# Kernel tuning notes

Hardware: AMD Instinct MI355X
Metric: run time of the kernel (lower is better)

## Reference

```python
"""Hybrid bidirectional encoder trunk (DEPTH layers) applied to two request groups with shared weights.

Each layer: h = RMSNorm(x); z = h @ W_in (one combined projection partitioned among all mixers);
four parallel mixers on their own column groups: HGRN2 (bidirectional gated linear recurrence with
state expansion, chunkwise), short gated convolution, differential attention (QK-norm, partial rotary),
bidirectional RWKV-7 time mixing; each branch projected to D_MODEL, merged by per-channel sigmoid gates
computed from h, one output projection, residual add; then x += W2 relu(W1 RMSNorm(x))^2.
16 learned meta tokens are prepended before layer 0 and dropped from the output.

Inputs : x_prompt (BATCH, SEQ, D_MODEL), x_sample (DEC_BATCH, DEC_SEQ, D_MODEL), weights.
Outputs: (y_prompt (BATCH, SEQ, D_MODEL), y_sample (DEC_BATCH, DEC_SEQ, D_MODEL)).
"""
import math
import jax
import jax.numpy as jnp
from jax import lax
import numpy as np

D_MODEL = 1024
BATCH = 8
SEQ = 4096
DEPTH = 2
DEC_BATCH = 4
DEC_SEQ = 4096

N_META = 16
NORM_EPS = 1e-6
N_BRANCH = 4
BRANCH_WIDTH = D_MODEL // 2
D_FF = 4 * D_MODEL

HG_WIDTH = BRANCH_WIDTH
HG_HEAD_DIM = 128
HG_HEADS = HG_WIDTH // HG_HEAD_DIM
HG_CHUNK = 64
LB_FLOOR = 1e-20

SC_WIDTH = BRANCH_WIDTH
SC_KSIZE = 3

DA_HEADS = 4
DA_QK_DIM = 64
DA_V_DIM = 2 * DA_QK_DIM
DA_QK_WIDTH = DA_HEADS * 2 * DA_QK_DIM
DA_WIDTH = DA_HEADS * DA_V_DIM
ROPE_THETA = 500000.0
ROPE_DIM = DA_QK_DIM // 4
Q_BLOCK = 128
SUBLN_EPS = 1e-5

RW_WIDTH = BRANCH_WIDTH
RW_HEAD_DIM = 64
RW_HEADS = RW_WIDTH // RW_HEAD_DIM
RW_DECAY_RANK = 64
RW_ICLR_RANK = 64
RW_GATE_RANK = 128
RW_LNX_EPS = 64e-5
RW_SIZES = (RW_WIDTH, RW_WIDTH, RW_WIDTH, RW_DECAY_RANK, RW_DECAY_RANK, RW_ICLR_RANK, RW_ICLR_RANK, RW_GATE_RANK)
RW_COLS = sum(RW_SIZES)
IN_SIZES = (HG_WIDTH,) * 5 + (SC_WIDTH,) * 3 + (DA_QK_WIDTH, DA_QK_WIDTH, DA_WIDTH, RW_COLS)
N_IN = sum(IN_SIZES)


def _split(z, sizes):
    return jnp.split(z, [int(c) for c in np.cumsum(sizes)[:-1]], axis=-1)


def rms_norm(x, g, eps=NORM_EPS):
    xf = x.astype(jnp.float32)
    y = xf * lax.rsqrt(jnp.mean(xf * xf, axis=-1, keepdims=True) + eps)
    return (y * g.astype(jnp.float32)).astype(x.dtype)


def rope_partial(x, pos):
    half = ROPE_DIM // 2
    inv = ROPE_THETA ** (-jnp.arange(half, dtype=jnp.float32) / half)
    ang = pos[:, None] * inv[None, :]
    cos, sin = jnp.cos(ang), jnp.sin(ang)
    x1 = x[..., :half].astype(jnp.float32)
    x2 = x[..., half:ROPE_DIM].astype(jnp.float32)
    rot = jnp.concatenate([x1 * cos - x2 * sin, x2 * cos + x1 * sin], axis=-1).astype(x.dtype)
    return jnp.concatenate([rot, x[..., ROPE_DIM:]], axis=-1)


def centred_shift(u):
    up = jnp.pad(u, ((0, 0), (1, 1), (0, 0)))
    return 0.5 * (up[:, :-2] + up[:, 2:])


def gla_chunk_scan(q, k, logf, v):
    B, H, T, DK = q.shape
    DV = v.shape[-1]
    n = T // HG_CHUNK

    def to_chunks(a):
        return jnp.moveaxis(a.reshape(B, H, n, HG_CHUNK, a.shape[-1]), 2, 0)

    causal = jnp.tril(jnp.ones((HG_CHUNK, HG_CHUNK), dtype=bool))[:, :, None]

    def step(S, inp):
        qi, ki, gi, vi = inp
        b = jnp.cumsum(gi, axis=2)
        diff = b[:, :, :, None, :] - b[:, :, None, :, :]
        decay = jnp.where(causal, jnp.exp(jnp.where(causal, diff, 0.0)), 0.0)
        attn = jnp.einsum('bhtk,bhtsk,bhsk->bhts', qi, decay, ki)
        o = (jnp.einsum('bhts,bhsv->bhtv', attn, vi)
             + jnp.einsum('bhtk,bhkv->bhtv', qi * jnp.exp(b), S))
        b_last = b[:, :, -1:, :]
        S = (jnp.exp(b_last[:, :, 0, :, None]) * S
             + jnp.einsum('bhsk,bhsv->bhkv', ki * jnp.exp(b_last - b), vi))
        return S, o

    S0 = jnp.zeros((B, H, DK, DV), jnp.float32)
    _, o = lax.scan(step, S0, (to_chunks(q), to_chunks(k), to_chunks(logf), to_chunks(v)))
    return jnp.moveaxis(o, 0, 2).reshape(B, H, T, DV)


def hgrn2_mixer(q, f_fwd, f_bwd, i, g, lb, onorm_g):
    dt = q.dtype
    B, L, _ = q.shape
    pad = (-N_META) % HG_CHUNK

    def heads(t):
        t = jnp.pad(t.astype(jnp.float32), ((0, 0), (pad, 0), (0, 0)))
        return t.reshape(B, L + pad, HG_HEADS, HG_HEAD_DIM).transpose(0, 2, 1, 3)

    qh, vh = heads(q), heads(i)
    outs = []
    for d, f_raw in enumerate((f_fwd, f_bwd)):
        lb_d = lb[d].astype(jnp.float32)
        logf = jnp.logaddexp(jnp.log(jnp.maximum(lb_d, LB_FLOOR)),
                             jnp.log1p(-lb_d) + jax.nn.log_sigmoid(f_raw.astype(jnp.float32)))
        seqs = (qh, heads(-jnp.expm1(logf)), heads(logf), vh)
        if d == 1:
            seqs = tuple(jnp.flip(t, axis=2) for t in seqs)
        o = gla_chunk_scan(*seqs)
        if d == 1:
            o = jnp.flip(o, axis=2)
        outs.append(o)
    o = (outs[0] + outs[1]).transpose(0, 2, 1, 3)[:, pad:]
    o = rms_norm(o, onorm_g.reshape(HG_HEADS, HG_HEAD_DIM)).reshape(B, L, HG_WIDTH)
    return (o * jax.nn.silu(g.astype(jnp.float32))).astype(dt)


def shortconv_mixer(b, c, h, conv_w):
    L = h.shape[1]
    half = SC_KSIZE // 2
    u = jnp.pad(c * h, ((0, 0), (half, half), (0, 0)))
    y = u[:, 0:L] * conv_w[0]
    for j in range(1, SC_KSIZE):
        y = y + u[:, j:j + L] * conv_w[j]
    return (b * y).astype(h.dtype)


def diff_attention_mixer(q, k, v, qn_g, kn_g, lam_p, subln_g, lam_init, pos):
    dt = v.dtype
    B, L, _ = q.shape
    q = q.reshape(B, L, DA_HEADS, 2, DA_QK_DIM).transpose(0, 2, 3, 1, 4)
    k = k.reshape(B, L, DA_HEADS, 2, DA_QK_DIM).transpose(0, 2, 3, 1, 4)
    v = v.reshape(B, L, DA_HEADS, DA_V_DIM).transpose(0, 2, 1, 3)
    q = rope_partial(rms_norm(q, qn_g), pos) * (DA_QK_DIM ** -0.5)
    k = rope_partial(rms_norm(k, kn_g), pos)
    lam_p = lam_p.astype(jnp.float32)
    lam = jnp.exp(jnp.sum(lam_p[0] * lam_p[1])) - jnp.exp(jnp.sum(lam_p[2] * lam_p[3])) + lam_init
    n_blk = -(-L // Q_BLOCK)
    qp = jnp.pad(q, ((0, 0), (0, 0), (0, 0), (0, n_blk * Q_BLOCK - L), (0, 0)))
    qb = jnp.moveaxis(qp.reshape(B, DA_HEADS, 2, n_blk, Q_BLOCK, DA_QK_DIM), 3, 0)

    def block(qi):
        s = jnp.einsum('bhmqd,bhmkd->bhmqk', qi, k).astype(jnp.float32)
        p = jax.nn.softmax(s, axis=-1)
        w = p[:, :, 0] - lam * p[:, :, 1]
        return jnp.einsum('bhqk,bhkv->bhqv', w.astype(dt), v)

    o = lax.map(block, qb)
    o = jnp.moveaxis(o, 0, 2).reshape(B, DA_HEADS, n_blk * Q_BLOCK, DA_V_DIM)[:, :, :L]
    o = rms_norm(o, subln_g, SUBLN_EPS) * (1.0 - lam_init)
    return o.transpose(0, 2, 1, 3).reshape(B, L, DA_WIDTH).astype(dt)


def rwkv7_scan(r, w, k, v, kk, a):
    B, L, H, N = r.shape

    def step(S, inp):
        rt, wt, kt, vt, kkt, at = inp
        sa = jnp.einsum('bhvk,bhk->bhv', S, -kkt)
        S = (S * wt[:, :, None, :] + sa[..., None] * (kkt * at)[:, :, None, :]
             + vt[..., None] * kt[:, :, None, :])
        return S, jnp.einsum('bhvk,bhk->bhv', S, rt)

    xs = tuple(jnp.moveaxis(t, 1, 0) for t in (r, w, k, v, kk, a))
    _, o = lax.scan(step, jnp.zeros((B, H, N, N), jnp.float32), xs)
    return jnp.moveaxis(o, 0, 1)


def rwkv7_mixer(cols, mu, w0, w2, a0, a2, g2, k_k, k_a, r_k, lnx_g, lnx_b):
    dt = cols.dtype
    B, L, _ = cols.shape
    u = cols.astype(jnp.float32)
    xm = u + mu * (centred_shift(u) - u)
    r, k, v, wl_f, wl_b, al_f, al_b, gl = _split(xm, RW_SIZES)

    def heads(t):
        return t.reshape(B, L, RW_HEADS, RW_HEAD_DIM)

    kk = heads(k * k_k)
    kk = kk / jnp.maximum(jnp.sqrt(jnp.sum(kk * kk, axis=-1, keepdims=True)), 1e-12)
    rh, vh = heads(r), heads(v)
    outs, keys = [], []
    for d, (wl, al) in enumerate(((wl_f, al_f), (wl_b, al_b))):
        wlog = -jax.nn.softplus(-(w0[d] + jnp.tanh(wl) @ w2[d])) - 0.5
        decay = heads(jnp.exp(-jnp.exp(wlog)))
        a = jax.nn.sigmoid(a0[d] + al @ a2[d])
        kd = heads(k * (1.0 + (a - 1.0) * k_a))
        seqs = (rh, decay, kd, vh, kk, heads(a))
        if d == 1:
            seqs = tuple(jnp.flip(t, axis=1) for t in seqs)
        o = rwkv7_scan(*seqs)
        if d == 1:
            o = jnp.flip(o, axis=1)
        outs.append(o)
        keys.append(kd)
    o = outs[0] + outs[1]
    mean = jnp.mean(o, axis=-1, keepdims=True)
    var = jnp.mean(jnp.square(o - mean), axis=-1, keepdims=True)
    o = ((o - mean) * lax.rsqrt(var + RW_LNX_EPS)).reshape(B, L, RW_WIDTH) * lnx_g + lnx_b
    bonus = jnp.sum(rh * (keys[0] + keys[1]) * r_k, axis=-1, keepdims=True) * vh
    y = (o + bonus.reshape(B, L, RW_WIDTH)) * (jax.nn.sigmoid(gl) @ g2)
    return y.astype(dt)


def encoder_layer(x, l, p, lb, pos):
    B, L, _ = x.shape
    h = rms_norm(x, p['norm_mix_g'][l])
    z = h @ p['w_in'][l]
    hq, hf_f, hf_b, hi, hg, sb, sc, sh, dq, dk, dv, rw = _split(z, IN_SIZES)
    y_hg = hgrn2_mixer(hq, hf_f, hf_b, hi, hg, lb, p['hgrn_onorm_g'][l])
    y_sc = shortconv_mixer(sb, sc, sh, p['conv_w'][l])
    y_da = diff_attention_mixer(dq, dk, dv, p['diff_qnorm_g'][l], p['diff_knorm_g'][l],
                                p['diff_lambda'][l], p['diff_subln_g'][l],
                                0.8 - 0.6 * math.exp(-0.3 * l), pos)
    y_rw = rwkv7_mixer(rw, p['rwkv_mu'][l], p['rwkv_w0'][l], p['rwkv_w2'][l], p['rwkv_a0'][l],
                       p['rwkv_a2'][l], p['rwkv_g2'][l], p['rwkv_k_k'][l], p['rwkv_k_a'][l],
                       p['rwkv_r_k'][l], p['rwkv_lnx_g'][l], p['rwkv_lnx_b'][l])
    gates = jax.nn.sigmoid(h @ p['w_gate'][l]).reshape(B, L, N_BRANCH, D_MODEL)
    merged = gates[:, :, 0] * (y_hg @ p['branch_proj'][l, 0])
    for n, y_n in enumerate((y_sc, y_da, y_rw), start=1):
        merged = merged + gates[:, :, n] * (y_n @ p['branch_proj'][l, n])
    x = x + merged @ p['w_out'][l]
    h2 = rms_norm(x, p['norm_mlp_g'][l])
    x = x + jnp.square(jax.nn.relu(h2 @ p['mlp_w1'][l])) @ p['mlp_w2'][l]
    return x


def trunk(x, p):
    B, S, _ = x.shape
    meta = jnp.broadcast_to(p['meta_tokens'].astype(x.dtype)[None], (B, N_META, D_MODEL))
    h = jnp.concatenate([meta, x], axis=1)
    pos = jnp.arange(N_META + S, dtype=jnp.float32)
    sm = jax.nn.softmax(p['hgrn_lb_logits'].astype(jnp.float32), axis=1)
    lb = jnp.cumsum(sm, axis=1) - sm[:, :1]
    for l in range(DEPTH):
        h = encoder_layer(h, l, p, lb[:, l], pos)
    return h[:, N_META:]


def setup_inputs(seed: int = 0) -> dict:
    key = jax.random.key(seed)
    keys = jax.random.split(key, 40)
    ks = (keys[i] for i in range(40))

    def nrm(shape, scale):
        return scale * jax.random.normal(next(ks), shape, jnp.float32)

    def gain(shape):
        return 1.0 + 0.02 * jax.random.normal(next(ks), shape, jnp.float32)

    def unif(shape, lo, hi):
        return jax.random.uniform(next(ks), shape, jnp.float32, lo, hi)

    return {
        'x_prompt': nrm((BATCH, SEQ, D_MODEL), 1.0),
        'x_sample': nrm((DEC_BATCH, DEC_SEQ, D_MODEL), 1.0),
        'meta_tokens': nrm((N_META, D_MODEL), 1.0),
        'norm_mix_g': gain((DEPTH, D_MODEL)),
        'w_in': nrm((DEPTH, D_MODEL, N_IN), D_MODEL ** -0.5),
        'hgrn_lb_logits': nrm((2, DEPTH, HG_WIDTH), 0.5),
        'hgrn_onorm_g': gain((DEPTH, HG_WIDTH)),
        'conv_w': nrm((DEPTH, SC_KSIZE, SC_WIDTH), SC_KSIZE ** -0.5),
        'diff_qnorm_g': gain((DEPTH, DA_QK_DIM)),
        'diff_knorm_g': gain((DEPTH, DA_QK_DIM)),
        'diff_lambda': nrm((DEPTH, 4, DA_QK_DIM), 0.1),
        'diff_subln_g': gain((DEPTH, DA_V_DIM)),
        'rwkv_mu': unif((DEPTH, RW_COLS), 0.0, 1.0),
        'rwkv_w0': unif((DEPTH, 2, RW_WIDTH), -6.5, -1.5),
        'rwkv_w2': nrm((DEPTH, 2, RW_DECAY_RANK, RW_WIDTH), 0.1 * RW_DECAY_RANK ** -0.5),
        'rwkv_a0': nrm((DEPTH, 2, RW_WIDTH), 0.1),
        'rwkv_a2': nrm((DEPTH, 2, RW_ICLR_RANK, RW_WIDTH), RW_ICLR_RANK ** -0.5),
        'rwkv_g2': nrm((DEPTH, RW_GATE_RANK, RW_WIDTH), RW_GATE_RANK ** -0.5),
        'rwkv_k_k': 0.85 + nrm((DEPTH, RW_WIDTH), 0.02),
        'rwkv_k_a': gain((DEPTH, RW_WIDTH)),
        'rwkv_r_k': nrm((DEPTH, RW_HEADS, RW_HEAD_DIM), 0.1),
        'rwkv_lnx_g': gain((DEPTH, RW_WIDTH)),
        'rwkv_lnx_b': nrm((DEPTH, RW_WIDTH), 0.02),
        'w_gate': nrm((DEPTH, D_MODEL, N_BRANCH * D_MODEL), D_MODEL ** -0.5),
        'branch_proj': nrm((DEPTH, N_BRANCH, BRANCH_WIDTH, D_MODEL), BRANCH_WIDTH ** -0.5),
        'w_out': nrm((DEPTH, D_MODEL, D_MODEL), D_MODEL ** -0.5),
        'norm_mlp_g': gain((DEPTH, D_MODEL)),
        'mlp_w1': nrm((DEPTH, D_MODEL, D_FF), D_MODEL ** -0.5),
        'mlp_w2': nrm((DEPTH, D_FF, D_MODEL), D_FF ** -0.5),
    }


def reference(x_prompt, x_sample, meta_tokens, norm_mix_g, w_in, hgrn_lb_logits, hgrn_onorm_g,
              conv_w, diff_qnorm_g, diff_knorm_g, diff_lambda, diff_subln_g, rwkv_mu, rwkv_w0,
              rwkv_w2, rwkv_a0, rwkv_a2, rwkv_g2, rwkv_k_k, rwkv_k_a, rwkv_r_k, rwkv_lnx_g,
              rwkv_lnx_b, w_gate, branch_proj, w_out, norm_mlp_g, mlp_w1, mlp_w2):
    p = {
        'meta_tokens': meta_tokens, 'norm_mix_g': norm_mix_g, 'w_in': w_in,
        'hgrn_lb_logits': hgrn_lb_logits, 'hgrn_onorm_g': hgrn_onorm_g, 'conv_w': conv_w,
        'diff_qnorm_g': diff_qnorm_g, 'diff_knorm_g': diff_knorm_g, 'diff_lambda': diff_lambda,
        'diff_subln_g': diff_subln_g, 'rwkv_mu': rwkv_mu, 'rwkv_w0': rwkv_w0, 'rwkv_w2': rwkv_w2,
        'rwkv_a0': rwkv_a0, 'rwkv_a2': rwkv_a2, 'rwkv_g2': rwkv_g2, 'rwkv_k_k': rwkv_k_k,
        'rwkv_k_a': rwkv_k_a, 'rwkv_r_k': rwkv_r_k, 'rwkv_lnx_g': rwkv_lnx_g,
        'rwkv_lnx_b': rwkv_lnx_b, 'w_gate': w_gate, 'branch_proj': branch_proj, 'w_out': w_out,
        'norm_mlp_g': norm_mlp_g, 'mlp_w1': mlp_w1, 'mlp_w2': mlp_w2,
    }
    y_prompt = trunk(x_prompt, p)
    y_sample = trunk(x_sample, p)
    return (y_prompt, y_sample)
```

## Files before the change

kernel.hip:

```cpp
#include <hip/hip_runtime.h>
#include <hip/hip_cooperative_groups.h>
#include <cstdio>
#include <cstdint>
namespace cg = cooperative_groups;
#define PROBE 0
#define DEV __device__ __forceinline__
__device__ __forceinline__ int lsd(int x) { asm volatile("" : "+s"(x)); return x; }
__device__ __forceinline__ int launder_tid(int wv) { int l; asm volatile("v_mbcnt_lo_u32_b32 %0, -1, 0\n\tv_mbcnt_hi_u32_b32 %0, -1, %0" : "=v"(l)); return wv * 64 + l; }
namespace pg8 {
#define PG8_LAS __attribute__((address_space(3)))
typedef unsigned short bf16_t;
typedef short bf16x8 __attribute__((ext_vector_type(8)));
typedef float f32x4 __attribute__((ext_vector_type(4)));
typedef unsigned u32x4 __attribute__((ext_vector_type(4)));
constexpr int BM = 256, BK = 64, HALF = 128, HTB = HALF * BK * 2  , STAGE_BYTES = 8 * HTB, NXCD = 8, WGM = 8;

__host__ __device__ __forceinline__ int lds_byte(int r, int c) { const int st = (r >> 4) * 2 + (c >> 5), rr = r & 15, cc = c & 31, ob = rr * 64 + cc * 2; return st * 1024 + (ob ^ (((ob >> 9) & 1) << 5)); }
__host__ __device__ __forceinline__ void stage_rc(int b, int& R, int& C) { const int st = b / 1024, sb = b % 1024, swz = sb ^ (((sb >> 9) & 1) << 5); R = (st >> 1) * 16 + swz / 64; C = (st & 1) * 32 + (swz % 64) / 2; }
__host__ __device__ __forceinline__ int perm32(int rho) { const int n = rho >> 4, i = rho & 15; return 8 * (i >> 2) + 4 * n + (i & 3); }

struct Unit { int pm, pn; };
struct Gemm { const bf16_t* A; const bf16_t* Bt; int M, N, K; int pn_per_ab; size_t ab_stride; };

struct StaticOrder {
    int nM, nN, nwg, G, c;
    __host__ __device__ void init(int M, int N, int G_, int c_) { nM = M / BM; nN = N / BM; nwg = nM * nN; G = G_; c = c_; }
    __host__ __device__ bool next(int i, Unit& u) const {
        const long L = (long)i * G + c; if (L >= nwg) return false;
        int wgid = (int)L; { const int q = nwg / NXCD, r = nwg % NXCD, xcd = wgid % NXCD, off = wgid / NXCD; wgid = (xcd < r ? xcd * (q + 1) : r * (q + 1) + (xcd - r) * q) + off; }
        const int nig = WGM * nN, gid = wgid / nig, fm = gid * WGM, gsz = (nM - fm) < WGM ? (nM - fm) : WGM;
        u.pm = fm + ((wgid % nig) % gsz); u.pn = (wgid % nig) / gsz; return true;
    }
    __device__ __forceinline__ void a_ready(const Unit&) const {}
    __device__ __forceinline__ void done(const Unit&) const {}
};

typedef float f32x2cv_t __attribute__((ext_vector_type(2))); typedef __bf16 bf16x2cv_t __attribute__((ext_vector_type(2)));
__device__ __forceinline__ unsigned cvt_pk_bf16(float lo, float hi) { const f32x2cv_t v = {lo, hi}; const bf16x2cv_t b = __builtin_convertvector(v, bf16x2cv_t); return __builtin_bit_cast(unsigned, b); }
typedef float f32x2 __attribute__((ext_vector_type(2)));
__device__ __forceinline__ float sigm(float x) { return __builtin_amdgcn_rcpf(1.0f + __expf(-x)); }
template <int ACT  > struct EpiBf {
    static constexpr bool PERM = true, AFTER_DRAIN = false;
    bf16_t* O; int ldc; size_t gstride;
    __device__ __forceinline__ void operator()(const f32x4 (&acc)[2][2][4][2], const Unit& u, int wr, int wc, int fr, int fq) const {
        const int row0 = u.pm * BM + wr * 64 + fr; int colt = u.pn * BM; bf16_t* base = O; int ld = ldc;
        if (gstride) { const int t = colt >> 9; colt &= 511; base += (size_t)t * gstride; ld = 512; }
        const int col0 = colt + wc * 32 + 8 * fq;
#pragma unroll
        for (int ai = 0; ai < 2; ++ai)
#pragma unroll
            for (int m = 0; m < 4; ++m) { bf16_t* rowp = base + (size_t)(row0 + ai * HALF + m * 16) * ld + col0;
#pragma unroll
                for (int bj = 0; bj < 2; ++bj) { f32x4 v0 = acc[ai][bj][m][0], v1 = acc[ai][bj][m][1];
                    if (ACT == 1) {
#pragma unroll
                        for (int i = 0; i < 4; ++i) { float a = fmaxf(v0[i], 0.f), b = fmaxf(v1[i], 0.f); v0[i] = a * a; v1[i] = b * b; } }
                    u32x4 w; w.x = cvt_pk_bf16(v0[0], v0[1]); w.y = cvt_pk_bf16(v0[2], v0[3]); w.z = cvt_pk_bf16(v1[0], v1[1]); w.w = cvt_pk_bf16(v1[2], v1[3]);
                    *(u32x4*)(rowp + bj * HALF) = w; } }
    }
};
struct EpiLR {
    static constexpr bool PERM = true, AFTER_DRAIN = false;
    bf16_t *s0, *s1, *s2, *s3, *s4; const float* w0; const float* a0;
    __device__ __forceinline__ void operator()(const f32x4 (&acc)[2][2][4][2], const Unit& u, int wr, int wc, int fr, int fq) const {
        const int row0 = u.pm * BM + wr * 64 + fr; const int colg = u.pn * BM; const int seg = colg >> 9; const int cb = colg & 511;
        bf16_t* base = seg == 0 ? s0 : seg == 1 ? s1 : seg == 2 ? s2 : seg == 3 ? s3 : s4;
        const int col0 = cb + wc * 32 + 8 * fq;
        const float* bsrc = seg < 2 ? w0 + seg * 512 : a0 + (seg & 1) * 512;
        const float sc = seg < 2 ? 0.6065306597f : 1.0f; const float bm = seg < 4 ? 1.f : 0.f; const bool act = seg < 4;
#pragma unroll
        for (int bj = 0; bj < 2; ++bj) {
            const f32x4 b0 = *(const f32x4*)(bsrc + col0 + bj * HALF) * bm, b1 = *(const f32x4*)(bsrc + col0 + bj * HALF + 4) * bm;
#pragma unroll
            for (int ai = 0; ai < 2; ++ai)
#pragma unroll
                for (int m = 0; m < 4; ++m) { bf16_t* rowp = base + (size_t)(row0 + ai * HALF + m * 16) * 512 + col0;
                    f32x4 v0 = acc[ai][bj][m][0] + b0, v1 = acc[ai][bj][m][1] + b1;
#pragma unroll
                    for (int i = 0; i < 4; ++i) { const float g0 = sc * sigm(v0[i]), g1 = sc * sigm(v1[i]); v0[i] = act ? g0 : v0[i]; v1[i] = act ? g1 : v1[i]; }
                    u32x4 w; w.x = cvt_pk_bf16(v0[0], v0[1]); w.y = cvt_pk_bf16(v0[2], v0[3]); w.z = cvt_pk_bf16(v1[0], v1[1]); w.w = cvt_pk_bf16(v1[2], v1[3]);
                    *(u32x4*)(rowp + bj * HALF) = w; __builtin_amdgcn_sched_barrier(0); }
        }
    }
};
struct EpiGate {
    static constexpr bool PERM = true, AFTER_DRAIN = false;
    const bf16_t* Pm; bf16_t* Mg;
    __device__ __forceinline__ void operator()(const f32x4 (&acc)[2][2][4][2], const Unit& u, int wr, int wc, int fr, int fq) const {
        const int row0 = u.pm * BM + wr * 64 + fr; const int ocol = u.pn * 64 + wc * 16 + fq * 4;
#pragma unroll
        for (int ai = 0; ai < 2; ++ai)
#pragma unroll
            for (int m = 0; m < 4; ++m) { const size_t row = (size_t)(row0 + ai * HALF + m * 16);
                float s0 = 0.f, s1 = 0.f, s2 = 0.f, s3 = 0.f;
#pragma unroll
                for (int bj = 0; bj < 2; ++bj)
#pragma unroll
                    for (int n = 0; n < 2; ++n) { const int br = bj * 2 + n;
                        const uint2 pw = *(const uint2*)(Pm + row * 4096 + br * 1024 + ocol);
                        const f32x4 a = acc[ai][bj][m][n];
                        s0 += sigm(a[0]) * __uint_as_float(pw.x << 16); s1 += sigm(a[1]) * __uint_as_float(pw.x & 0xffff0000u);
                        s2 += sigm(a[2]) * __uint_as_float(pw.y << 16); s3 += sigm(a[3]) * __uint_as_float(pw.y & 0xffff0000u); }
                uint2 o; o.x = cvt_pk_bf16(s0, s1); o.y = cvt_pk_bf16(s2, s3);
                *(uint2*)(Mg + row * 1024 + ocol) = o; }
    }
};
struct EpiResid {
    static constexpr bool PERM = true, AFTER_DRAIN = false;
    const float* om; const float* mt; float* nm; float* xmb; int g; int rlim;
    __device__ __forceinline__ void operator()(const f32x4 (&acc)[2][2][4][2], const Unit& u, int wr, int wc, int fr, int fq) const {
        const int row0 = u.pm * BM + wr * 64 + fr; const int col0 = u.pn * BM + wc * 32 + 8 * fq;
#pragma unroll
        for (int ai = 0; ai < 2; ++ai)
#pragma unroll
            for (int m = 0; m < 4; ++m) { const int r = row0 + ai * HALF + m * 16;
                if (r < rlim) {
                    const int mi = r - 16384;
                    float* dmeta = xmb + (size_t)(mi < 64 ? g * 64 + mi : ((mi >> 6) - 1) * 64 + (mi & 63)) * 1024;
                    const float* src = r < 16384 ? om + (size_t)r * 1024 : (mt ? mt + (size_t)(mi & 15) * 1024 : (const float*)dmeta);
                    float* dst = r < 16384 ? nm + (size_t)r * 1024 : dmeta;
#pragma unroll
                    for (int bj = 0; bj < 2; ++bj)
#pragma unroll
                        for (int n = 0; n < 2; ++n) { const int c = col0 + bj * HALF + 4 * n;
                            const f32x4 xo = *(const f32x4*)(src + c); *(f32x4*)(dst + c) = xo + acc[ai][bj][m][n]; } } }
    }
};
template <class Epi, class Sched, bool ALIGN_EPI = false, bool SP2 = false>
__device__ __forceinline__ void gemm_phase(PG8_LAS unsigned char* lds, const Gemm g, const Sched& S, const Epi& E, int wv) {
    const int tid = launder_tid(wv), wid = __builtin_amdgcn_readfirstlane(tid >> 6), lane = tid & 63, wr = wid >> 2, wc = wid & 3, fr = lane & 15, fq = lane >> 4;
    const int K = g.K, nt = K / BK;
    unsigned voffA[2], voffB[2];
#pragma unroll
    for (int i = 0; i < 2; ++i) { int R, C; stage_rc(tid * 16 + i * 8192, R, C); const int Rb = Epi::PERM ? ((R & ~31) + perm32(R & 31)) : R;
        voffA[i] = (unsigned)(R * K + C) * 2u; voffB[i] = (unsigned)(Rb * K + C) * 2u; }
    const size_t kstep = (size_t)(BK * 2);
    const size_t hstep = (size_t)HALF * K * 2;
    const size_t tstep = 2 * hstep;
    const unsigned ldsw = (unsigned)wid * 1024u;
    const int aoff = lds_byte(wr * 64 + fr, fq * 8), boff = lds_byte(wc * 32 + fr, fq * 8);
#define PG8_SA(b, h) (((b) * 2 + (h)) * HTB)
#define PG8_SB(b, h) ((4 + (b) * 2 + (h)) * HTB)
#define PG8_STAGE(bufoff, gbase, voff) do { _Pragma("unroll") for (int _i = 0; _i < 2; ++_i) \
        __builtin_amdgcn_global_load_lds((const unsigned*)((const char*)(gbase) + (voff)[_i]), (PG8_LAS unsigned*)(lds + (bufoff) + ldsw + _i * 8192), 16, 0, 0); } while (0)
#define PG8_LDA(dst, b, h) do { _Pragma("unroll") for (int m = 0; m < 4; ++m) _Pragma("unroll") for (int k = 0; k < 2; ++k) dst[m][k] = *(const PG8_LAS bf16x8*)(lds + PG8_SA(b, h) + aoff + m * 2048 + k * 1024); } while (0)
#define PG8_LDB(dst, b, h) do { _Pragma("unroll") for (int n = 0; n < 2; ++n) _Pragma("unroll") for (int k = 0; k < 2; ++k) dst[n][k] = *(const PG8_LAS bf16x8*)(lds + PG8_SB(b, h) + boff + n * 2048 + k * 1024); } while (0)
#define PG8_MMA(ai, bj, At, Bt) do { __builtin_amdgcn_s_setprio(1); _Pragma("unroll") for (int m = 0; m < 4; ++m) _Pragma("unroll") for (int n = 0; n < 2; ++n) _Pragma("unroll") for (int k = 0; k < 2; ++k) \
        acc[ai][bj][m][n] = __builtin_amdgcn_mfma_f32_16x16x32_bf16(Bt[n][k], At[m][k], acc[ai][bj][m][n], 0, 0, 0); __builtin_amdgcn_s_setprio(0); } while (0)
#define PG8_WAIT_V(n) asm volatile("s_waitcnt vmcnt(" #n ")" ::: "memory")
#define PG8_WAIT_L(n) asm volatile("s_waitcnt lgkmcnt(" #n ")" ::: "memory")
#define PG8_BAR __builtin_amdgcn_s_barrier()
#define PG8_SCHED __builtin_amdgcn_sched_barrier(0)
    Unit cur, nxt; int ui = 0;
    if (!S.next(0, cur)) return;
    f32x4 acc[2][2][4][2];
#pragma unroll
    for (int a = 0; a < 2; ++a)
#pragma unroll
        for (int b = 0; b < 2; ++b)
#pragma unroll
            for (int m = 0; m < 4; ++m)
#pragma unroll
                for (int n = 0; n < 2; ++n) { float z_ = 0.f; asm volatile("" : "+v"(z_)); acc[a][b][m][n] = (f32x4){z_, z_, z_, z_}; }
    bf16x8 At[4][2], B0[2][2], B1[2][2];
    const char* cA = (const char*)g.A + (g.pn_per_ab ? (size_t)(cur.pn / g.pn_per_ab) * g.ab_stride : (size_t)0) + (size_t)cur.pm * tstep; const char* cB = (const char*)g.Bt + (size_t)cur.pn * tstep;
    S.a_ready(cur);
    if constexpr (SP2) {
        PG8_STAGE(PG8_SB(0, 0), cB, voffB); PG8_STAGE(PG8_SB(0, 1), cB + hstep, voffB); PG8_STAGE(PG8_SA(0, 0), cA, voffA); PG8_STAGE(PG8_SA(0, 1), cA + hstep, voffA);
        if (wr == 1) PG8_BAR;
        PG8_WAIT_V(2); PG8_BAR;
        PG8_STAGE(PG8_SB(1, 0), cB + kstep, voffB); PG8_STAGE(PG8_SA(1, 0), cA + kstep, voffA); PG8_STAGE(PG8_SB(1, 1), cB + hstep + kstep, voffB);
        PG8_WAIT_V(6); PG8_BAR;
    } else {
        PG8_STAGE(PG8_SB(0, 0), cB, voffB); PG8_STAGE(PG8_SA(0, 0), cA, voffA); PG8_STAGE(PG8_SB(0, 1), cB + hstep, voffB); PG8_STAGE(PG8_SA(0, 1), cA + hstep, voffA);
        if (wr == 1) PG8_BAR;
        PG8_WAIT_V(4); PG8_BAR;
        PG8_STAGE(PG8_SB(1, 0), cB + kstep, voffB); PG8_STAGE(PG8_SA(1, 0), cA + kstep, voffA); PG8_STAGE(PG8_SB(1, 1), cB + hstep + kstep, voffB);
        PG8_WAIT_V(6); PG8_BAR;
    }
    for (;;) {
        const bool has_next = S.next(ui + 1, nxt);
        const char* nA = has_next ? (const char*)g.A + (g.pn_per_ab ? (size_t)(nxt.pn / g.pn_per_ab) * g.ab_stride : (size_t)0) + (size_t)nxt.pm * tstep : cA; const char* nB = has_next ? (const char*)g.Bt + (size_t)nxt.pn * tstep : cB;
#pragma unroll 1
        for (int t = 0; t < nt; t += 2) {
            const bool last = (t == nt - 2);
            const char* a1 = cA + (size_t)(t + 1) * kstep;
            const char* a2 = last ? nA : cA + (size_t)(t + 2) * kstep; const char* b2 = last ? nB : cB + (size_t)(t + 2) * kstep;
            const char* a3 = a2 + kstep; const char* b3 = b2 + kstep;
            if (last && has_next) S.a_ready(nxt);
            if constexpr (SP2) {
            PG8_LDB(B0, 0, 0); PG8_LDB(B1, 0, 1); PG8_SCHED; PG8_LDA(At, 0, 0); PG8_STAGE(PG8_SA(1, 1), a1 + hstep, voffA);
            PG8_WAIT_V(8); PG8_WAIT_L(0); PG8_BAR; PG8_MMA(0, 0, At, B0); PG8_MMA(0, 1, At, B1); PG8_BAR; PG8_SCHED;
            PG8_LDA(At, 0, 1); PG8_STAGE(PG8_SB(0, 0), b2, voffB); PG8_STAGE(PG8_SB(0, 1), b2 + hstep, voffB); PG8_STAGE(PG8_SA(0, 0), a2, voffA);
            PG8_WAIT_V(8); PG8_WAIT_L(0); PG8_BAR; PG8_MMA(1, 0, At, B0); PG8_MMA(1, 1, At, B1); PG8_BAR; PG8_SCHED;
            PG8_LDB(B0, 1, 0); PG8_LDB(B1, 1, 1); PG8_SCHED; PG8_LDA(At, 1, 0); PG8_STAGE(PG8_SA(0, 1), a2 + hstep, voffA);
            PG8_WAIT_V(8); PG8_WAIT_L(0); PG8_BAR; PG8_MMA(0, 0, At, B0); PG8_MMA(0, 1, At, B1); PG8_BAR; PG8_SCHED;
            PG8_LDA(At, 1, 1); PG8_STAGE(PG8_SB(1, 0), b3, voffB); PG8_STAGE(PG8_SB(1, 1), b3 + hstep, voffB); PG8_STAGE(PG8_SA(1, 0), a3, voffA);
            PG8_WAIT_V(8); PG8_WAIT_L(0); PG8_BAR; PG8_MMA(1, 0, At, B0); PG8_MMA(1, 1, At, B1); PG8_BAR; PG8_SCHED;
            } else {
            PG8_LDB(B0, 0, 0); PG8_SCHED; PG8_LDA(At, 0, 0); PG8_STAGE(PG8_SA(1, 1), a1 + hstep, voffA);
            PG8_WAIT_L(8); PG8_BAR; PG8_WAIT_L(0); PG8_MMA(0, 0, At, B0); PG8_BAR; PG8_SCHED;
            PG8_LDB(B1, 0, 1); PG8_STAGE(PG8_SB(0, 0), b2, voffB);
            PG8_BAR; PG8_WAIT_L(0); PG8_MMA(0, 1, At, B1); PG8_BAR;
            PG8_LDA(At, 0, 1); PG8_STAGE(PG8_SA(0, 0), a2, voffA);
            PG8_BAR; PG8_WAIT_L(0); PG8_MMA(1, 0, At, B0); PG8_BAR; PG8_SCHED;
            PG8_STAGE(PG8_SB(0, 1), b2 + hstep, voffB);
            PG8_WAIT_V(6); PG8_BAR; PG8_MMA(1, 1, At, B1); PG8_BAR;
            PG8_LDB(B0, 1, 0); PG8_SCHED; PG8_LDA(At, 1, 0); PG8_STAGE(PG8_SA(0, 1), a2 + hstep, voffA);
            PG8_WAIT_L(8); PG8_BAR; PG8_WAIT_L(0); PG8_MMA(0, 0, At, B0); PG8_BAR; PG8_SCHED;
            PG8_LDB(B1, 1, 1); PG8_STAGE(PG8_SB(1, 0), b3, voffB);
            PG8_BAR; PG8_WAIT_L(0); PG8_MMA(0, 1, At, B1); PG8_BAR;
            PG8_LDA(At, 1, 1); PG8_STAGE(PG8_SA(1, 0), a3, voffA);
            PG8_BAR; PG8_WAIT_L(0); PG8_MMA(1, 0, At, B0); PG8_BAR; PG8_SCHED;
            PG8_STAGE(PG8_SB(1, 1), b3 + hstep, voffB);
            PG8_WAIT_V(6); PG8_BAR; PG8_MMA(1, 1, At, B1); PG8_BAR;
            }
        }
        if constexpr (ALIGN_EPI) { if (wr == 0) PG8_BAR; }
        if constexpr (!Epi::AFTER_DRAIN) { E(acc, cur, wr, wc, fr, fq); S.done(cur); }
        if (!has_next) break;
#pragma unroll
        for (int a = 0; a < 2; ++a)
#pragma unroll
            for (int b = 0; b < 2; ++b)
#pragma unroll
                for (int m = 0; m < 4; ++m)
#pragma unroll
                    for (int n = 0; n < 2; ++n) { float z_ = 0.f; asm volatile("" : "+v"(z_)); acc[a][b][m][n] = (f32x4){z_, z_, z_, z_}; }
        cur = nxt; cA = nA; cB = nB; ++ui;
        if constexpr (ALIGN_EPI) { if (wr == 1) PG8_BAR; }
    }
    PG8_WAIT_V(0);
    if constexpr (!ALIGN_EPI) { if (wr == 0) PG8_BAR; }
    PG8_BAR;
    if constexpr (Epi::AFTER_DRAIN) { E.fused(acc, cur, wr, wc, fr, fq, lds, wid, lane); S.done(cur); }
#undef PG8_SA
#undef PG8_SB
#undef PG8_STAGE
#undef PG8_LDA
#undef PG8_LDB
#undef PG8_MMA
#undef PG8_WAIT_V
#undef PG8_WAIT_L
#undef PG8_BAR
#undef PG8_SCHED
}
}
typedef unsigned short bf16_t;
typedef short bf16x8 __attribute__((ext_vector_type(8)));
typedef float f32x4 __attribute__((ext_vector_type(4)));
typedef float f32x16 __attribute__((ext_vector_type(16)));
constexpr int LSEQ = 4112, TREAL = 16384, TG = 16448, TGP = 16640, NGRP = 3;
constexpr size_t SLOT_E = (size_t)TGP * 512;
constexpr size_t SLOT_B = SLOT_E * 2;
constexpr size_t MiB = 1u << 20;
constexpr size_t WS_XMETA = 1 * MiB, WS_DECAY = 2 * MiB, WS_SIDE = 3 * MiB + 512 * 1024, WS_W = 5 * MiB, WS_SLOTS = 53 * MiB;
constexpr size_t WS_NEED = 512 * MiB;
static_assert(WS_SLOTS + 25 * SLOT_B + (size_t)(16448 - 11408) * 8960 <= 512 * MiB, "record tail fits the workspace");
constexpr size_t WO_IN = 0, WO_G = 7864320, WO_BP = 12058624, WO_OUT = 14155776, WO_1 = 15204352, WO_2 = 19398656, WO_LR = 23592960;
constexpr int LDS_BYTES = 140 * 1024;
enum { I_XP = 0, I_XS, I_META, I_NMIX, I_WIN, I_LBL, I_ONORM, I_CONV, I_QN, I_KN, I_LAM, I_SUBLN, I_MU, I_W0, I_W2, I_A0, I_A2, I_G2, I_KK, I_KA, I_RK, I_LNG, I_LNB, I_WG, I_BP, I_WOUT, I_NMLP, I_W1, I_W2M };
struct Params { const float* in[29]; float* out; unsigned char* ws; };
typedef const __attribute__((address_space(4))) Params* KParamsPtr;
DEV KParamsPtr kparams() { KParamsPtr p = (KParamsPtr)__builtin_amdgcn_kernarg_segment_ptr(); asm volatile("" : "+s"(p)); return p; }
DEV Params load_params() { KParamsPtr p = kparams(); Params r;
#pragma unroll
    for (int i = 0; i < 29; ++i) r.in[i] = p->in[i];
    r.out = p->out; r.ws = p->ws; return r; }
DEV unsigned zero_u() { unsigned z = 0u; asm volatile("" : "+v"(z)); return z; }

#define ROWPRO const int tid_ = launder_tid(wv); const int lane = tid_ & 63; const int gw = bid * 8 + __builtin_amdgcn_readfirstlane(tid_ >> 6); const int ngw = nb * 8;
DEV float bf2f(unsigned short u) { return __uint_as_float((unsigned)u << 16); }
DEV unsigned pk2(float lo, float hi) { return pg8::cvt_pk_bf16(lo, hi); }
DEV void unpack8(const uint4 w, float* f) {
    f[0] = __uint_as_float(w.x << 16); f[1] = __uint_as_float(w.x & 0xffff0000u); f[2] = __uint_as_float(w.y << 16); f[3] = __uint_as_float(w.y & 0xffff0000u);
    f[4] = __uint_as_float(w.z << 16); f[5] = __uint_as_float(w.z & 0xffff0000u); f[6] = __uint_as_float(w.w << 16); f[7] = __uint_as_float(w.w & 0xffff0000u); }
DEV uint4 pack8(const float* f) { uint4 o; o.x = pk2(f[0], f[1]); o.y = pk2(f[2], f[3]); o.z = pk2(f[4], f[5]); o.w = pk2(f[6], f[7]); return o; }
DEV bf16_t* slotp(const Params& P, int s) { return (bf16_t*)(P.ws + WS_SLOTS + (size_t)s * SLOT_B); }
DEV int row_of(int sl, int p) { return p >= 16 ? sl * 4096 + p - 16 : TREAL + sl * 16 + p; }
DEV void pos_of(int r, int& sl, int& p) { if (r < TREAL) { sl = r >> 12; p = (r & 4095) + 16; } else { const int m = r - TREAL; sl = m >> 4; p = m & 15; } }
DEV float wave_sum(float v) {
#pragma unroll
    for (int o = 1; o < 64; o <<= 1) v += __shfl_xor(v, o);
    return v; }
DEV float red8(float v) { v += __shfl_xor(v, 1); v += __shfl_xor(v, 2); v += __shfl_xor(v, 4); return v; }
DEV f32x4 mfma16(bf16x8 a, bf16x8 b, f32x4 c) { return __builtin_amdgcn_mfma_f32_16x16x32_bf16(a, b, c, 0, 0, 0); }
DEV f32x16 mfma32(bf16x8 a, bf16x8 b, f32x16 c) { return __builtin_amdgcn_mfma_f32_32x32x16_bf16(a, b, c, 0, 0, 0); }
DEV const float* x_in_row(const Params& P, int g, int r) {
    if (r < TREAL) return (g < 2 ? P.in[I_XP] + (size_t)g * TREAL * 1024 : P.in[I_XS]) + (size_t)r * 1024;
    return P.in[I_META] + (size_t)((r - TREAL) & 15) * 1024; }
DEV float* x_cur_row(const Params& P, int g, int r) {
    if (r < TREAL) return P.out + ((size_t)g * TREAL + r) * 1024;
    const int m = r - TREAL;
    return (float*)(P.ws + WS_XMETA) + (size_t)(m < 64 ? g * 64 + m : ((m >> 6) - 1) * 64 + (m & 63)) * 1024; }

DEV int gate_row(int n) { const int br = n >> 10, c = n & 1023, pn = c >> 6, oc = c & 63, wc = oc >> 4, fq = (oc >> 2) & 3, i = oc & 3; return pn * 256 + (br >> 1) * 128 + wc * 32 + fq * 8 + (br & 1) * 4 + i; }
template <int MODE> DEV void wt_items(const float* __restrict__ W, int K, int N, bf16_t* WT, int row_off, float* scr, int gw, int ngw, int lane) {
    const int nblk = N >> 5, items = (K >> 6) * nblk;
    for (int it = gw; it < items; it += ngw) {
        const int kb = it / nblk, nbk = it - kb * nblk, k0 = 64 * kb, n0 = 32 * nbk;
#pragma unroll 8
        for (int i = 0; i < 32; ++i) { const int kk = 2 * i + (lane >> 5); scr[kk * 33 + (lane & 31)] = W[(size_t)(k0 + kk) * N + n0 + (lane & 31)]; }
        asm volatile("s_waitcnt lgkmcnt(0)" ::: "memory");
        const int c = lane & 7;
#pragma unroll
        for (int j = 0; j < 4; ++j) { const int n = (lane >> 3) + 8 * j; const float* sp = scr + (8 * c) * 33 + n;
            uint4 o; o.x = pk2(sp[0 * 33], sp[1 * 33]); o.y = pk2(sp[2 * 33], sp[3 * 33]); o.z = pk2(sp[4 * 33], sp[5 * 33]); o.w = pk2(sp[6 * 33], sp[7 * 33]);
            const int dr = MODE == 1 ? gate_row(n0 + n) : n0 + n + row_off;
            *(uint4*)(WT + (size_t)dr * K + k0 + 8 * c) = o; }
        asm volatile("s_waitcnt lgkmcnt(0)" ::: "memory");
    }
}
DEV void phase_weights(const Params& P0, int layer, unsigned char* lds, int bid, int nb, int wv) {
    Params P = load_params(); asm volatile("" : "+s"(P.ws));
    const int tid = launder_tid(wv), lane = tid & 63, w = __builtin_amdgcn_readfirstlane(tid >> 6);
    const int gtid = bid * 512 + tid, gth = nb * 512, gw = bid * 8 + w, ngw = nb * 8;
    float* scr = (float*)(lds + w * 8448);
    bf16_t* W = (bf16_t*)(P.ws + WS_W);
    wt_items<0>(P.in[I_WIN] + (size_t)layer * 1024 * 7552, 1024, 7552, W + WO_IN, 0, scr, gw, ngw, lane);
    for (int it = gtid; it < 128 * 128; it += gth) { const unsigned z = zero_u(); *(uint4*)(W + WO_IN + (size_t)7552 * 1024 + (size_t)it * 8) = make_uint4(z, z, z, z); }
    wt_items<1>(P.in[I_WG] + (size_t)layer * 1024 * 4096, 1024, 4096, W + WO_G, 0, scr, gw, ngw, lane);
    for (int n = 0; n < 4; ++n) wt_items<0>(P.in[I_BP] + (size_t)(layer * 4 + n) * 512 * 1024, 512, 1024, W + WO_BP, n * 1024, scr, gw, ngw, lane);
    wt_items<0>(P.in[I_WOUT] + (size_t)layer * 1024 * 1024, 1024, 1024, W + WO_OUT, 0, scr, gw, ngw, lane);
    wt_items<0>(P.in[I_W1] + (size_t)layer * 1024 * 4096, 1024, 4096, W + WO_1, 0, scr, gw, ngw, lane);
    wt_items<0>(P.in[I_W2M] + (size_t)layer * 4096 * 1024, 4096, 1024, W + WO_2, 0, scr, gw, ngw, lane);
    for (int it = gtid; it < 2560 * 48; it += gth) {
        const int row = it / 48, k8 = it - row * 48, seg = row >> 9, c = row & 511, k0 = k8 * 8;
        float v[8];
#pragma unroll
        for (int j = 0; j < 8; ++j) { const int k = k0 + j; float x = 0.f;
            if (seg == 0) { if (k < 64) x = P.in[I_W2][((size_t)(layer * 2 + 0) * 64 + k) * 512 + c]; }
            else if (seg == 1) { if (k >= 64 && k < 128) x = P.in[I_W2][((size_t)(layer * 2 + 1) * 64 + (k - 64)) * 512 + c]; }
            else if (seg == 2) { if (k >= 128 && k < 192) x = P.in[I_A2][((size_t)(layer * 2 + 0) * 64 + (k - 128)) * 512 + c]; }
            else if (seg == 3) { if (k >= 192 && k < 256) x = P.in[I_A2][((size_t)(layer * 2 + 1) * 64 + (k - 192)) * 512 + c]; }
            else { if (k >= 256) x = P.in[I_G2][((size_t)layer * 128 + (k - 256)) * 512 + c]; }
            v[j] = x; }
        *(uint4*)(W + WO_LR + (size_t)row * 384 + k0) = pack8(v);
    }
}

DEV void phase_rmsnorm(const Params& P0, int g, bool src_in, int gain_idx, int layer, int nrows, int nvalid, int bid, int nb, int wv) {
    Params P = load_params(); asm volatile("" : "+s"(P.ws));
    ROWPRO
    const float* gain = P.in[gain_idx] + layer * 1024;
    bf16_t* H = slotp(P, 0);
    for (int r = gw; r < nrows; r += ngw) {
        uint2* o8 = (uint2*)(H + (size_t)r * 1024) + lane;
        if (r >= nvalid) {
#pragma unroll
            for (int j = 0; j < 4; ++j) { const unsigned z = zero_u(); o8[64 * j] = make_uint2(z, z); }
            continue; }
        const f32x4* xr = (const f32x4*)(src_in ? x_in_row(P, g, r) : (const float*)x_cur_row(P, g, r)) + lane;
        f32x4 v[4]; float s = 0.f;
#pragma unroll
        for (int j = 0; j < 4; ++j) { v[j] = xr[64 * j]; s += (v[j].x * v[j].x + v[j].y * v[j].y) + (v[j].z * v[j].z + v[j].w * v[j].w); }
        const float rs = rsqrtf(wave_sum(s) * (1.f / 1024.f) + 1e-6f);
#pragma unroll
        for (int j = 0; j < 4; ++j) { const f32x4 gg = *((const f32x4*)gain + lane + 64 * j);
            o8[64 * j] = make_uint2(pk2(v[j].x * rs * gg.x, v[j].y * rs * gg.y), pk2(v[j].z * rs * gg.z, v[j].w * rs * gg.w)); }
    }
}
DEV void phase_da_prep(const Params& P0, int layer, int bid, int nb, int wv) {
    Params P = load_params(); asm volatile("" : "+s"(P.ws));
    ROWPRO
    const float inv8[8] = {1.0f, 0.19392274474868576f, 0.03760603093086393f, 0.007292664737217109f, 0.001414213562373095f, 0.0002742481756762073f, 5.318295896944988e-05f, 1.031338537721246e-05f};
    const int d0 = (lane & 7) * 8;
    float gq[8], gk[8];
#pragma unroll
    for (int j = 0; j < 8; ++j) { gq[j] = P.in[I_QN][layer * 64 + d0 + j]; gk[j] = P.in[I_KN][layer * 64 + d0 + j]; }
    for (int r = gw; r < TG; r += ngw) {
        int sl, p; pos_of(r, sl, p);
        float cs[8], sn[8];
#pragma unroll
        for (int j = 0; j < 8; ++j) { const float ang = (float)p * inv8[j]; double a = (double)ang; a -= 6.283185307179586 * __builtin_rint(a * 0.15915494309189535); const float rr = (float)a; cs[j] = __cosf(rr); sn[j] = __sinf(rr); }
#pragma unroll
        for (int which = 0; which < 2; ++which) {
            uint4* ptr = (uint4*)(slotp(P, 10 + which) + (size_t)r * 512) + lane;
            float f[8]; unpack8(*ptr, f);
            float ss = 0.f;
#pragma unroll
            for (int j = 0; j < 8; ++j) ss += f[j] * f[j];
            ss = red8(ss);
            const float rs = rsqrtf(ss * (1.f / 64.f) + 1e-6f);
#pragma unroll
            for (int j = 0; j < 8; ++j) f[j] = f[j] * rs * (which == 0 ? gq[j] : gk[j]);
#pragma unroll
            for (int j = 0; j < 8; ++j) { const float pr = __shfl_xor(f[j], 1);
                if ((lane & 7) == 0) f[j] = f[j] * cs[j] - pr * sn[j];
                else if ((lane & 7) == 1) f[j] = f[j] * cs[j] + pr * sn[j]; }
            if (which == 0) {
#pragma unroll
                for (int j = 0; j < 8; ++j) f[j] *= 0.18033688011112042f; }
            *ptr = pack8(f);
        }
    }
}
DEV void phase_conv(const Params& P0, int layer, int bid, int nb, int wv) {
    Params P = load_params(); asm volatile("" : "+s"(P.ws));
    ROWPRO
    const int c0 = lane * 8;
    float w0[8], w1[8], w2[8];
#pragma unroll
    for (int j = 0; j < 8; ++j) { w0[j] = P.in[I_CONV][(layer * 3 + 0) * 512 + c0 + j]; w1[j] = P.in[I_CONV][(layer * 3 + 1) * 512 + c0 + j]; w2[j] = P.in[I_CONV][(layer * 3 + 2) * 512 + c0 + j]; }
    const bf16_t* SB = slotp(P, 7); const bf16_t* SC = slotp(P, 8); const bf16_t* SH = slotp(P, 9); bf16_t* Y = slotp(P, 3);
    for (int r = gw; r < TG; r += ngw) {
        int sl, p; pos_of(r, sl, p);
        float acc[8], a[8], b[8];
        unpack8(*((const uint4*)(SC + (size_t)r * 512) + lane), a); unpack8(*((const uint4*)(SH + (size_t)r * 512) + lane), b);
#pragma unroll
        for (int j = 0; j < 8; ++j) acc[j] = a[j] * b[j] * w1[j];
        if (p > 0) { const int rp = row_of(sl, p - 1);
            unpack8(*((const uint4*)(SC + (size_t)rp * 512) + lane), a); unpack8(*((const uint4*)(SH + (size_t)rp * 512) + lane), b);
#pragma unroll
            for (int j = 0; j < 8; ++j) acc[j] += a[j] * b[j] * w0[j]; }
        if (p < LSEQ - 1) { const int rn = row_of(sl, p + 1);
            unpack8(*((const uint4*)(SC + (size_t)rn * 512) + lane), a); unpack8(*((const uint4*)(SH + (size_t)rn * 512) + lane), b);
#pragma unroll
            for (int j = 0; j < 8; ++j) acc[j] += a[j] * b[j] * w2[j]; }
        unpack8(*((const uint4*)(SB + (size_t)r * 512) + lane), a);
#pragma unroll
        for (int j = 0; j < 8; ++j) acc[j] *= a[j];
        *((uint4*)(Y + (size_t)r * 512) + lane) = pack8(acc);
    }
}
DEV void phase_rw_prep(const Params& P0, int layer, int bid, int nb, int wv) {
    Params P = load_params(); asm volatile("" : "+s"(P.ws));
    ROWPRO
    const float* mu = P.in[I_MU] + (size_t)layer * 1920;
    for (int r = gw; r < TG; r += ngw) {
        int sl, p; pos_of(r, sl, p);
        const int rp = p > 0 ? row_of(sl, p - 1) : -1, rn = p < LSEQ - 1 ? row_of(sl, p + 1) : -1;
#pragma unroll
        for (int grp = 0; grp < 4; ++grp) {
            if (grp == 3 && lane >= 48) break;
            const int c0 = (grp < 3 ? grp * 512 : 1536) + lane * 8;
            const bf16_t* src = slotp(P, 13 + (c0 >> 9)) + (c0 & 511);
            float u[8], up[8], un[8], xm[8];
            unpack8(*(const uint4*)(src + (size_t)r * 512), u);
            if (rp >= 0) unpack8(*(const uint4*)(src + (size_t)rp * 512), up); else {
#pragma unroll
                for (int j = 0; j < 8; ++j) up[j] = 0.f; }
            if (rn >= 0) unpack8(*(const uint4*)(src + (size_t)rn * 512), un); else {
#pragma unroll
                for (int j = 0; j < 8; ++j) un[j] = 0.f; }
#pragma unroll
            for (int j = 0; j < 8; ++j) xm[j] = u[j] + mu[c0 + j] * (0.5f * (up[j] + un[j]) - u[j]);
            if (grp < 3) {
                *((uint4*)(slotp(P, 17 + grp) + (size_t)r * 512) + lane) = pack8(xm);
                if (grp == 1) {
                    float kk[8], ss = 0.f;
#pragma unroll
                    for (int j = 0; j < 8; ++j) { kk[j] = xm[j] * P.in[I_KK][layer * 512 + c0 - 512 + j]; ss += kk[j] * kk[j]; }
                    ss = red8(ss);
                    const float inv = 1.0f / fmaxf(sqrtf(ss), 1e-12f);
#pragma unroll
                    for (int j = 0; j < 8; ++j) kk[j] *= inv;
                    *((uint4*)(slotp(P, 20) + (size_t)r * 512) + lane) = pack8(kk); }
            } else {
                const int a0 = lane * 8;
                float o[8];
#pragma unroll
                for (int j = 0; j < 8; ++j) { const float x = xm[j];
                    if (a0 < 128) { const float e = __expf(2.f * x); o[j] = 1.f - 2.f / (e + 1.f); }
                    else if (a0 < 256) o[j] = x;
                    else o[j] = 1.f / (1.f + __expf(-x)); }
                *((uint4*)(slotp(P, 21) + (size_t)r * 384) + lane) = pack8(o);
            }
        }
    }
    for (int r = TG + gw; r < TGP; r += ngw) if (lane < 48) { const unsigned z = zero_u(); *((uint4*)(slotp(P, 21) + (size_t)r * 384) + lane) = make_uint4(z, z, z, z); }
}
DEV void phase_rw_post(const Params& P0, int layer, int g, int nrows, int bid, int nb, int wv) {
    Params P = load_params(); asm volatile("" : "+s"(P.ws));
    ROWPRO
    const int c0 = lane * 8;
    float ka[8], rk[8], lg[8], lb[8];
#pragma unroll
    for (int j = 0; j < 8; ++j) { ka[j] = P.in[I_KA][layer * 512 + c0 + j]; rk[j] = P.in[I_RK][layer * 512 + c0 + j]; lg[j] = P.in[I_LNG][layer * 512 + c0 + j]; lb[j] = P.in[I_LNB][layer * 512 + c0 + j]; }
    for (int r = gw; r < nrows; r += ngw) {
        float of[8], ob[8], o[8];
        unpack8(*((const uint4*)(slotp(P, 15) + (size_t)r * 512) + lane), of); unpack8(*((const uint4*)(slotp(P, 16) + (size_t)r * 512) + lane), ob);
        float s = 0.f;
#pragma unroll
        for (int j = 0; j < 8; ++j) { o[j] = of[j] + ob[j]; s += o[j]; }
        const float mean = red8(s) * (1.f / 64.f);
        float q = 0.f;
#pragma unroll
        for (int j = 0; j < 8; ++j) { o[j] -= mean; q += o[j] * o[j]; }
        const float rs = rsqrtf(red8(q) * (1.f / 64.f) + 64e-5f);
        float rr[8], kk[8], vv[8], af[8], ab[8], gg[8];
        unpack8(*((const uint4*)(slotp(P, 17) + (size_t)r * 512) + lane), rr); unpack8(*((const uint4*)(slotp(P, 18) + (size_t)r * 512) + lane), kk);
        unpack8(*((const uint4*)(slotp(P, 19) + (size_t)r * 512) + lane), vv); unpack8(*((const uint4*)(slotp(P, 24) + (size_t)r * 512) + lane), af);
        unpack8(*((const uint4*)(slotp(P, 13) + (size_t)r * 512) + lane), ab); unpack8(*((const uint4*)(slotp(P, 14) + (size_t)r * 512) + lane), gg);
        float bs = 0.f;
#pragma unroll
        for (int j = 0; j < 8; ++j) { const float kd = kk[j] * (2.f + (af[j] + ab[j] - 2.f) * ka[j]); bs += rr[j] * kd * rk[j]; }
        bs = red8(bs);
        float y[8];
#pragma unroll
        for (int j = 0; j < 8; ++j) y[j] = (o[j] * rs * lg[j] + lb[j] + bs * vv[j]) * gg[j];
        const uint4 yv = pack8(y);
        *((uint4*)(slotp(P, 5) + (size_t)r * 512) + lane) = yv;
        if (layer == 0 && g < 2 && r >= TREAL) {
            bf16_t* sd = (bf16_t*)(P.ws + WS_SIDE) + (size_t)g * 4 * 64 * 512 + (size_t)(r - TREAL) * 512;
#pragma unroll
            for (int k = 0; k < 3; ++k) *((uint4*)(sd + (size_t)k * 64 * 512) + lane) = *((const uint4*)(slotp(P, 2 + k) + (size_t)r * 512) + lane);
            *((uint4*)(sd + (size_t)3 * 64 * 512) + lane) = yv; }
    }
    if (layer == 0 && g == 2) {
        for (int m2 = gw; m2 < 128; m2 += ngw) { const bf16_t* sd = (const bf16_t*)(P.ws + WS_SIDE) + (size_t)(m2 >> 6) * 4 * 64 * 512 + (size_t)(m2 & 63) * 512;
#pragma unroll
            for (int k = 0; k < 4; ++k) *((uint4*)(slotp(P, 2 + k) + (size_t)(TG + m2) * 512) + lane) = *((const uint4*)(sd + (size_t)k * 64 * 512) + lane); }
    }
}
DEV void hg_gate(float x, float lbv, float& lg, float& kk) {
    const float e = __expf(-fabsf(x)); const float sp = 1.f / (1.f + e);
    const float s = x >= 0.f ? sp : e * sp, s1 = x >= 0.f ? e * sp : sp;
    const float f = fmaxf(lbv, 1e-20f) + (1.f - lbv) * s;
    lg = __logf(f); kk = (1.f - lbv) * s1; }
DEV float hg_lb(const Params& P, int layer, int dir, int col) {
    if (layer == 0) return 0.f;
    const float a = P.in[I_LBL][(dir * 2 + 0) * 512 + col], b = P.in[I_LBL][(dir * 2 + 1) * 512 + col];
    return 1.f / (1.f + __expf(a - b)); }
DEV int hg_row(int sl, int c, int j, bool& valid) { if (c == 0) { valid = j < 16; return TREAL + sl * 16 + j; } valid = true; return sl * 4096 + (c - 1) * 64 + j; }
DEV void hg_cumsum(float* Lb, float* Bt, float* Seg, int dir, int tid) {
    const int ch = tid & 127, seg = tid >> 7;
    float v[16];
#pragma unroll
    for (int i = 0; i < 16; ++i) v[i] = Lb[(seg * 16 + i) * 128 + ch];
    if (dir == 0) {
#pragma unroll
        for (int i = 1; i < 16; ++i) v[i] += v[i - 1];
        Seg[seg * 128 + ch] = v[15];
    } else {
#pragma unroll
        for (int i = 14; i >= 0; --i) v[i] += v[i + 1];
        Seg[seg * 128 + ch] = v[0];
    }
    __syncthreads();
    const float s0 = Seg[ch], s1 = Seg[128 + ch], s2 = Seg[256 + ch], s3 = Seg[384 + ch];
    float off;
    if (dir == 0) off = seg == 0 ? 0.f : seg == 1 ? s0 : seg == 2 ? s0 + s1 : s0 + s1 + s2;
    else off = seg == 3 ? 0.f : seg == 2 ? s3 : seg == 1 ? s3 + s2 : s3 + s2 + s1;
#pragma unroll
    for (int i = 0; i < 16; ++i) Lb[(seg * 16 + i) * 128 + ch] = v[i] + off;
    if (seg == 0) Bt[ch] = (s0 + s1) + (s2 + s3);
}
DEV void phase_hg1(const Params& P0, int layer, unsigned char* lds, int bid, int nb, int wv) {
    Params P = load_params(); asm volatile("" : "+s"(P.ws));
    float* Lb = (float*)lds; bf16_t* KlT = (bf16_t*)(lds + 32768); bf16_t* VT = (bf16_t*)(lds + 32768 + 18432); float* Bt = (float*)(lds + 69632); float* Seg = (float*)(lds + 70656);
    float* X = (float*)slotp(P, 17); float* DC = (float*)(P.ws + WS_DECAY);
    const int tid = launder_tid(wv), lane = tid & 63, w = __builtin_amdgcn_readfirstlane(tid >> 6), j = tid >> 3, c0 = (tid & 7) * 16, l15 = lane & 15, quad = lane >> 4;
    for (int unit = bid; unit < 32 * 65; unit += nb) {
        const int chain = unit / 65, c = unit - chain * 65, sl = chain >> 3, head = (chain >> 1) & 3, dir = chain & 1;
        bool valid; const int r = hg_row(sl, c, j, valid);
        float lg[16], kk[16]; uint4 vv[2] = {make_uint4(0, 0, 0, 0), make_uint4(0, 0, 0, 0)};
        if (valid) {
            float fr[16];
            const uint4* fp = (const uint4*)(slotp(P, 3 + dir) + (size_t)r * 512 + head * 128 + c0);
            unpack8(fp[0], fr); unpack8(fp[1], fr + 8);
            const uint4* vp = (const uint4*)(slotp(P, 5) + (size_t)r * 512 + head * 128 + c0); vv[0] = vp[0]; vv[1] = vp[1];
#pragma unroll
            for (int e = 0; e < 16; ++e) hg_gate(fr[e], hg_lb(P, layer, dir, head * 128 + c0 + e), lg[e], kk[e]);
        } else {
#pragma unroll
            for (int e = 0; e < 16; ++e) { lg[e] = 0.f; kk[e] = 0.f; } }
#pragma unroll
        for (int e = 0; e < 16; e += 4) *(f32x4*)(Lb + j * 128 + c0 + e) = (f32x4){lg[e], lg[e + 1], lg[e + 2], lg[e + 3]};
        __syncthreads();
        hg_cumsum(Lb, Bt, Seg, dir, tid);
        __syncthreads();
        float vf[16]; unpack8(vv[0], vf); unpack8(vv[1], vf + 8);
#pragma unroll
        for (int e = 0; e < 16; ++e) { const float kl = kk[e] * __expf(Bt[c0 + e] - Lb[j * 128 + c0 + e]);
            KlT[(c0 + e) * 72 + j] = (bf16_t)(pk2(kl, 0.f) & 0xffffu); VT[(c0 + e) * 72 + j] = (bf16_t)(__float_as_uint(vf[e]) >> 16); }
        if (tid < 128) DC[(size_t)(chain * 65 + c) * 128 + tid] = __expf(Bt[tid]);
        __syncthreads();
        f32x4 acc[8];
#pragma unroll
        for (int ct = 0; ct < 8; ++ct) acc[ct] = (f32x4){0.f, 0.f, 0.f, 0.f};
#pragma unroll
        for (int ks = 0; ks < 2; ++ks) { const bf16x8 a = *(const bf16x8*)(VT + (w * 16 + l15) * 72 + ks * 32 + quad * 8);
#pragma unroll
            for (int ct = 0; ct < 8; ++ct) { const bf16x8 b = *(const bf16x8*)(KlT + (ct * 16 + l15) * 72 + ks * 32 + quad * 8); acc[ct] = mfma16(a, b, acc[ct]); } }
        float* xo = X + (size_t)(chain * 65 + c) * 16384;
#pragma unroll
        for (int ct = 0; ct < 8; ++ct)
#pragma unroll
            for (int jj = 0; jj < 4; ++jj) xo[(w * 16 + quad * 4 + jj) * 128 + ct * 16 + l15] = acc[ct][jj];
        __syncthreads();
    }
}
DEV void phase_hg2(const Params& P0, int bid, int nb, int wv) {
    Params P = load_params(); asm volatile("" : "+s"(P.ws));
    const int gtid = bid * 512 + launder_tid(wv), gth = nb * 512;
    f32x4* X = (f32x4*)slotp(P, 17); const f32x4* DC = (const f32x4*)(P.ws + WS_DECAY);
    for (int e = gtid; e < 32 * 4096; e += gth) {
        const int chain = e >> 12, e4 = e & 4095, dir = chain & 1;
        f32x4 S = (f32x4){0.f, 0.f, 0.f, 0.f};
#pragma unroll 5
        for (int step = 0; step < 65; ++step) { const int c = dir ? 64 - step : step;
            const size_t idx = (size_t)(chain * 65 + c) * 4096 + e4;
            const f32x4 kv = X[idx]; const f32x4 dc = DC[(size_t)(chain * 65 + c) * 32 + (e4 & 31)];
            X[idx] = S; S = dc * S + kv; }
    }
}
DEV void phase_hg3(const Params& P0, int layer, unsigned char* lds, int bid, int nb, int wv) {
    Params P = load_params(); asm volatile("" : "+s"(P.ws));
    float* Lb = (float*)lds; bf16_t* Qs = (bf16_t*)(lds + 32768); bf16_t* Ks = (bf16_t*)(lds + 50176); bf16_t* Am = (bf16_t*)(lds + 67584);
    bf16_t* VT = (bf16_t*)(lds + 76800); bf16_t* Sb = (bf16_t*)(lds + 95232); float* Bt = (float*)(lds + 130048); float* Seg = (float*)(lds + 132096); float* Ost = (float*)lds;
    const float* X = (const float*)slotp(P, 17);
    const int tid = launder_tid(wv), lane = tid & 63, w = __builtin_amdgcn_readfirstlane(tid >> 6), j = tid >> 3, c0 = (tid & 7) * 16, l15 = lane & 15, quad = lane >> 4;
    const int tt = w >> 1, st0 = (w & 1) * 2, vt0 = (w & 1) * 4;
    const int cfirst = layer == 0 ? 0 : 1;
    const int ncb = 65 - cfirst;
    for (int unit = bid; unit < 16 * ncb; unit += nb) {
        const int sh = unit / ncb, c = unit - sh * ncb + cfirst, sl = sh >> 2, head = sh & 3;
        bool valid; const int r = hg_row(sl, c, j, valid);
        float q[16]; uint4 gv[2] = {make_uint4(0, 0, 0, 0), make_uint4(0, 0, 0, 0)};
        if (valid) {
            const uint4* qp = (const uint4*)(slotp(P, 2) + (size_t)r * 512 + head * 128 + c0); unpack8(qp[0], q); unpack8(qp[1], q + 8);
            const uint4* vp = (const uint4*)(slotp(P, 5) + (size_t)r * 512 + head * 128 + c0); float vf[16]; unpack8(vp[0], vf); unpack8(vp[1], vf + 8);
#pragma unroll
            for (int e = 0; e < 16; ++e) VT[(c0 + e) * 72 + j] = (bf16_t)(__float_as_uint(vf[e]) >> 16);
            const uint4* gp = (const uint4*)(slotp(P, 6) + (size_t)r * 512 + head * 128 + c0); gv[0] = gp[0]; gv[1] = gp[1];
        } else {
#pragma unroll
            for (int e = 0; e < 16; ++e) { q[e] = 0.f; VT[(c0 + e) * 72 + j] = 0; } }
        f32x4 accA[2], accO[4];
#pragma unroll
        for (int i = 0; i < 2; ++i) accA[i] = (f32x4){0.f, 0.f, 0.f, 0.f};
#pragma unroll
        for (int i = 0; i < 4; ++i) accO[i] = (f32x4){0.f, 0.f, 0.f, 0.f};
#pragma unroll 1
        for (int dir = 0; dir < 2; ++dir) {
            float lg[16], kk[16];
            if (valid) { float fr[16];
                const uint4* fp = (const uint4*)(slotp(P, 3 + dir) + (size_t)r * 512 + head * 128 + c0); unpack8(fp[0], fr); unpack8(fp[1], fr + 8);
#pragma unroll
                for (int e = 0; e < 16; ++e) hg_gate(fr[e], hg_lb(P, layer, dir, head * 128 + c0 + e), lg[e], kk[e]);
            } else {
#pragma unroll
                for (int e = 0; e < 16; ++e) { lg[e] = 0.f; kk[e] = 0.f; } }
#pragma unroll
            for (int e = 0; e < 16; e += 4) *(f32x4*)(Lb + j * 128 + c0 + e) = (f32x4){lg[e], lg[e + 1], lg[e + 2], lg[e + 3]};
            __syncthreads();
            hg_cumsum(Lb, Bt, Seg, dir, tid);
            __syncthreads();
            {
                float qs[16], ks[16];
#pragma unroll
                for (int e = 0; e < 16; ++e) { const float b = Lb[j * 128 + c0 + e], rf = Lb[32 * 128 + c0 + e]; qs[e] = q[e] * __expf(b - rf); ks[e] = kk[e] * __expf(rf - b); }
                *(uint4*)(Qs + j * 136 + c0) = pack8(qs); *(uint4*)(Qs + j * 136 + c0 + 8) = pack8(qs + 8);
                *(uint4*)(Ks + j * 136 + c0) = pack8(ks); *(uint4*)(Ks + j * 136 + c0 + 8) = pack8(ks + 8);
            }
            {
                const int chain = sl * 8 + head * 2 + dir; const f32x4* xs = (const f32x4*)(X + (size_t)(chain * 65 + c) * 16384 + (size_t)(tid >> 2) * 128 + (tid & 3) * 32);
#pragma unroll
                for (int i = 0; i < 4; ++i) { const f32x4 a = xs[2 * i], b = xs[2 * i + 1]; uint4 o; o.x = pk2(a[0], a[1]); o.y = pk2(a[2], a[3]); o.z = pk2(b[0], b[1]); o.w = pk2(b[2], b[3]);
                    *(uint4*)(Sb + (tid >> 2) * 136 + (tid & 3) * 32 + i * 8) = o; }
            }
            __syncthreads();
            {
                f32x4 t0 = (f32x4){0.f, 0.f, 0.f, 0.f}, t1 = t0;
#pragma unroll
                for (int k4 = 0; k4 < 4; ++k4) { const bf16x8 a = *(const bf16x8*)(Qs + (tt * 16 + l15) * 136 + k4 * 32 + quad * 8);
                    const bf16x8 b0 = *(const bf16x8*)(Ks + ((st0 + 0) * 16 + l15) * 136 + k4 * 32 + quad * 8); const bf16x8 b1 = *(const bf16x8*)(Ks + ((st0 + 1) * 16 + l15) * 136 + k4 * 32 + quad * 8);
                    t0 = mfma16(a, b0, t0); t1 = mfma16(a, b1, t1); }
#pragma unroll
                for (int jj = 0; jj < 4; ++jj) { const int t = tt * 16 + quad * 4 + jj, s0 = (st0 + 0) * 16 + l15, s1 = (st0 + 1) * 16 + l15;
                    const bool k0 = dir == 0 ? s0 <= t : s0 >= t, k1 = dir == 0 ? s1 <= t : s1 >= t;
                    accA[0][jj] += k0 ? t0[jj] : 0.f; accA[1][jj] += k1 ? t1[jj] : 0.f; }
            }
            __syncthreads();
            {   float qg[16];
#pragma unroll
                for (int e = 0; e < 16; ++e) qg[e] = q[e] * __expf(Lb[j * 128 + c0 + e]);
                *(uint4*)(Qs + j * 136 + c0) = pack8(qg); *(uint4*)(Qs + j * 136 + c0 + 8) = pack8(qg + 8); }
            __syncthreads();
#pragma unroll
            for (int k4 = 0; k4 < 4; ++k4) { const bf16x8 a = *(const bf16x8*)(Qs + (tt * 16 + l15) * 136 + k4 * 32 + quad * 8);
#pragma unroll
                for (int v4 = 0; v4 < 4; ++v4) { const bf16x8 b = *(const bf16x8*)(Sb + ((vt0 + v4) * 16 + l15) * 136 + k4 * 32 + quad * 8); accO[v4] = mfma16(a, b, accO[v4]); } }
            __syncthreads();
        }
#pragma unroll
        for (int s2 = 0; s2 < 2; ++s2)
#pragma unroll
            for (int jj = 0; jj < 4; ++jj) Am[(tt * 16 + quad * 4 + jj) * 72 + (st0 + s2) * 16 + l15] = (bf16_t)(pk2(accA[s2][jj], 0.f) & 0xffffu);
        __syncthreads();
#pragma unroll
        for (int ks = 0; ks < 2; ++ks) { const bf16x8 a = *(const bf16x8*)(Am + (tt * 16 + l15) * 72 + ks * 32 + quad * 8);
#pragma unroll
            for (int v4 = 0; v4 < 4; ++v4) { const bf16x8 b = *(const bf16x8*)(VT + ((vt0 + v4) * 16 + l15) * 72 + ks * 32 + quad * 8); accO[v4] = mfma16(a, b, accO[v4]); } }
#pragma unroll
        for (int v4 = 0; v4 < 4; ++v4)
#pragma unroll
            for (int jj = 0; jj < 4; ++jj) Ost[(tt * 16 + quad * 4 + jj) * 132 + (vt0 + v4) * 16 + l15] = accO[v4][jj];
        __syncthreads();
        {   float o[16], ss = 0.f;
#pragma unroll
            for (int e = 0; e < 16; ++e) { o[e] = Ost[j * 132 + c0 + e]; ss += o[e] * o[e]; }
            ss = red8(ss);
            const float rs = rsqrtf(ss * (1.f / 128.f) + 1e-6f);
            float gf[16]; unpack8(gv[0], gf); unpack8(gv[1], gf + 8);
#pragma unroll
            for (int e = 0; e < 16; ++e) { const float gg = gf[e]; o[e] = o[e] * rs * P.in[I_ONORM][layer * 512 + head * 128 + c0 + e] * (gg / (1.f + __expf(-gg))); }
            if (valid) { uint4* yp = (uint4*)(slotp(P, 2) + (size_t)r * 512 + head * 128 + c0); yp[0] = pack8(o); yp[1] = pack8(o + 8); }
        }
        __syncthreads();
    }
}
DEV void phase_vtrans(const Params& P0, unsigned char* lds, int bid, int nb, int wv) {
    Params P = load_params(); asm volatile("" : "+s"(P.ws));
    bf16_t* T = (bf16_t*)lds;
    const bf16_t* V = slotp(P, 12); bf16_t* VTg = slotp(P, 6);
    const int tid = launder_tid(wv);
    for (int unit = bid; unit < 4 * 65 * 8; unit += nb) {
        const int sl = unit / 520, rem = unit - sl * 520, pt = rem >> 3, vdt = rem & 7;
        { const int tok = tid >> 3, c8 = (tid & 7) * 8, p = pt * 64 + tok;
          uint4 v = make_uint4(0, 0, 0, 0);
          if (p < LSEQ) v = *(const uint4*)(V + (size_t)row_of(sl, p) * 512 + vdt * 64 + c8);
          *(uint4*)(T + tok * 72 + c8) = v; }
        __syncthreads();
        { const int vd = tid >> 3, t8 = (tid & 7) * 8;
          unsigned short e[8];
#pragma unroll
          for (int i = 0; i < 8; ++i) { const int pp = t8 + i; const int sp = (pp & ~12) | (((pp >> 2) & 1) << 3) | (((pp >> 3) & 1) << 2); e[i] = T[sp * 72 + vd]; }
          uint4 o; o.x = e[0] | ((unsigned)e[1] << 16); o.y = e[2] | ((unsigned)e[3] << 16); o.z = e[4] | ((unsigned)e[5] << 16); o.w = e[6] | ((unsigned)e[7] << 16);
          *(uint4*)(VTg + (size_t)(sl * 512 + vdt * 64 + vd) * 4160 + pt * 64 + t8) = o; }
        __syncthreads();
    }
}
DEV int crow(int r, int hi) { return (r & 3) + 8 * (r >> 2) + 4 * hi; }
typedef unsigned u32x4_t __attribute__((ext_vector_type(4)));
struct AttnStage { u32x4_t k0, k1, v0, v1; };
DEV void attn_stage_load(const Params& P, int sl, int head, int kt, int tid, AttnStage& st) {
    const bf16_t* Kg = slotp(P, 11); const bf16_t* VTg = slotp(P, 6);
    { const int ci = tid, krow = ci >> 4, kc = ci & 15; const int p = kt * 64 + krow; const int r = p < LSEQ ? row_of(sl, p) : 0; st.k0 = *(const u32x4_t*)(Kg + (size_t)r * 512 + head * 128 + kc * 8); }
    { const int ci = tid + 512, krow = ci >> 4, kc = ci & 15; const int p = kt * 64 + krow; const int r = p < LSEQ ? row_of(sl, p) : 0; st.k1 = *(const u32x4_t*)(Kg + (size_t)r * 512 + head * 128 + kc * 8); }
    { const int vi = tid, vrow = vi >> 3, vc = vi & 7; st.v0 = *(const u32x4_t*)(VTg + (size_t)(sl * 512 + head * 128 + vrow) * 4160 + kt * 64 + vc * 8); }
    { const int vi = tid + 512, vrow = vi >> 3, vc = vi & 7; st.v1 = *(const u32x4_t*)(VTg + (size_t)(sl * 512 + head * 128 + vrow) * 4160 + kt * 64 + vc * 8); }
}
DEV void attn_stage_store(unsigned char* buf, int tid, const AttnStage& st) {
    bf16_t* Kt = (bf16_t*)buf; bf16_t* Vt = (bf16_t*)(buf + 17408);
    { const int ci = tid, krow = ci >> 4, kc = ci & 15; *(u32x4_t*)(Kt + krow * 136 + kc * 8) = st.k0; }
    { const int ci = tid + 512, krow = ci >> 4, kc = ci & 15; *(u32x4_t*)(Kt + krow * 136 + kc * 8) = st.k1; }
    { const int vi = tid, vrow = vi >> 3, vc = vi & 7; *(u32x4_t*)(Vt + vrow * 72 + vc * 8) = st.v0; }
    { const int vi = tid + 512, vrow = vi >> 3, vc = vi & 7; *(u32x4_t*)(Vt + vrow * 72 + vc * 8) = st.v1; }
}
DEV void phase_attn(const Params& P0, int layer, unsigned char* lds, int ufirst, int ustride, int wv) {
    Params P = load_params(); asm volatile("" : "+s"(P.ws));
    const int tid = launder_tid(wv), lane = tid & 63, w = __builtin_amdgcn_readfirstlane(tid >> 6), map = w >> 2, qsub = w & 3, qi = lane & 31, hi = lane >> 5;
    const float lam_init = layer == 0 ? 0.2f : 0.35550906759096934f;
    float lam;
    { const float* lp = P.in[I_LAM] + (size_t)layer * 256; float s1 = 0.f, s2 = 0.f;
      for (int i = 0; i < 64; ++i) { s1 += lp[i] * lp[64 + i]; s2 += lp[128 + i] * lp[192 + i]; }
      lam = __expf(s1) - __expf(s2) + lam_init; }
    const int nqb = layer == 0 ? 33 : 32;
    float* Ex = (float*)lds;
    for (int unit = ufirst; unit < 16 * nqb; unit += ustride) {
        const int sh = unit / nqb, qb = unit - sh * nqb, sl = sh >> 2, head = sh & 3;
        const int qrow0 = qb < 32 ? sl * 4096 + qb * 128 : TREAL + sl * 16; const int nvalid = qb < 32 ? 128 : 16;
        bf16x8 Qf[4];
        { const bf16_t* qp = slotp(P, 10) + (size_t)(qrow0 + qsub * 32 + qi) * 512 + head * 128 + map * 64 + hi * 8;
#pragma unroll
          for (int ds = 0; ds < 4; ++ds) Qf[ds] = *(const bf16x8*)(qp + ds * 16); }
        AttnStage st;
        attn_stage_load(P, sl, head, 0, tid, st); attn_stage_store(lds, tid, st); attn_stage_load(P, sl, head, 1, tid, st);
        __syncthreads();
        f32x16 O[4];
#pragma unroll
        for (int v = 0; v < 4; ++v)
#pragma unroll
            for (int r = 0; r < 16; ++r) O[v][r] = 0.f;
        float m_run = -INFINITY, l_run = 0.f;
#pragma unroll 1
        for (int kt = 0; kt < 65; ++kt) {
            if (kt + 1 < 65) attn_stage_store(lds + ((kt + 1) & 1) * 35840, tid, st);
            if (kt + 2 < 65) attn_stage_load(P, sl, head, kt + 2, tid, st);
            const unsigned char* buf = lds + (kt & 1) * 35840;
            const bf16_t* Kb = (const bf16_t*)buf; const bf16_t* Vb = (const bf16_t*)(buf + 17408);
            f32x16 S0, S1;
#pragma unroll
            for (int r = 0; r < 16; ++r) { S0[r] = 0.f; S1[r] = 0.f; }
#pragma unroll
            for (int ds = 0; ds < 4; ++ds) {
                const bf16x8 a0 = *(const bf16x8*)(Kb + qi * 136 + map * 64 + ds * 16 + hi * 8);
                const bf16x8 a1 = *(const bf16x8*)(Kb + (32 + qi) * 136 + map * 64 + ds * 16 + hi * 8);
                S0 = mfma32(a0, Qf[ds], S0); S1 = mfma32(a1, Qf[ds], S1); }
            if (kt == 64) {
#pragma unroll
                for (int r = 0; r < 16; ++r) { if (crow(r, hi) >= 16) S0[r] = -INFINITY; S1[r] = -INFINITY; } }
            float mx = -INFINITY;
#pragma unroll
            for (int r = 0; r < 16; ++r) mx = fmaxf(mx, fmaxf(S0[r], S1[r]));
            { const auto sw = __builtin_amdgcn_permlane32_swap(__float_as_uint(mx), __float_as_uint(mx), false, false); mx = fmaxf(__uint_as_float(sw[0]), __uint_as_float(sw[1])); }
            const float m_new = fmaxf(m_run, mx); const float alpha = __builtin_amdgcn_exp2f(m_run - m_new); m_run = m_new;
            float ps = 0.f;
#pragma unroll
            for (int r = 0; r < 16; ++r) { S0[r] = __builtin_amdgcn_exp2f(S0[r] - m_new); S1[r] = __builtin_amdgcn_exp2f(S1[r] - m_new); ps += S0[r] + S1[r]; }
            l_run = l_run * alpha + ps;
            if (__builtin_amdgcn_ballot_w64(alpha != 1.0f) != 0ull) {
#pragma unroll
                for (int v = 0; v < 4; ++v)
#pragma unroll
                    for (int r = 0; r < 16; ++r) O[v][r] *= alpha; }
            bf16x8 pf[2][2];
#pragma unroll
            for (int half = 0; half < 2; ++half) {
                uint4 a, b;
                a.x = pk2(S0[half * 8 + 0], S0[half * 8 + 1]); a.y = pk2(S0[half * 8 + 2], S0[half * 8 + 3]); a.z = pk2(S0[half * 8 + 4], S0[half * 8 + 5]); a.w = pk2(S0[half * 8 + 6], S0[half * 8 + 7]);
                b.x = pk2(S1[half * 8 + 0], S1[half * 8 + 1]); b.y = pk2(S1[half * 8 + 2], S1[half * 8 + 3]); b.z = pk2(S1[half * 8 + 4], S1[half * 8 + 5]); b.w = pk2(S1[half * 8 + 6], S1[half * 8 + 7]);
                pf[0][half] = __builtin_bit_cast(bf16x8, a); pf[1][half] = __builtin_bit_cast(bf16x8, b); }
#pragma unroll
            for (int v = 0; v < 4; ++v)
#pragma unroll
                for (int sub = 0; sub < 2; ++sub)
#pragma unroll
                    for (int half = 0; half < 2; ++half) {
                        const bf16x8 av = *(const bf16x8*)(Vb + (v * 32 + qi) * 72 + sub * 32 + half * 16 + hi * 8);
                        O[v] = mfma32(av, pf[sub][half], O[v]); }
            __syncthreads();
        }
        const float l_tot = l_run + __shfl_xor(l_run, 32); const float inv = 1.0f / l_tot;
        if (map == 1) {
#pragma unroll
            for (int v = 0; v < 4; ++v)
#pragma unroll
                for (int r = 0; r < 16; ++r) Ex[(qsub * 32 + qi) * 132 + v * 32 + crow(r, hi)] = O[v][r] * inv; }
        __syncthreads();
        if (map == 0) {
            float ss = 0.f;
#pragma unroll
            for (int v = 0; v < 4; ++v)
#pragma unroll
                for (int r = 0; r < 16; ++r) { const float o = O[v][r] * inv - lam * Ex[(qsub * 32 + qi) * 132 + v * 32 + crow(r, hi)]; O[v][r] = o; ss += o * o; }
            ss += __shfl_xor(ss, 32);
            const float rs = rsqrtf(ss * (1.f / 128.f) + 1e-5f) * (1.f - lam_init);
            if (qsub * 32 + qi < nvalid) {
                bf16_t* yp = slotp(P, 4) + (size_t)(qrow0 + qsub * 32 + qi) * 512 + head * 128;
#pragma unroll
                for (int v = 0; v < 4; ++v)
#pragma unroll
                    for (int rg = 0; rg < 4; ++rg) { const int vd0 = v * 32 + 8 * rg + 4 * hi; const f32x4 gg = *(const f32x4*)(P.in[I_SUBLN] + layer * 128 + vd0);
                        uint2 o; o.x = pk2(O[v][rg * 4 + 0] * rs * gg[0], O[v][rg * 4 + 1] * rs * gg[1]); o.y = pk2(O[v][rg * 4 + 2] * rs * gg[2], O[v][rg * 4 + 3] * rs * gg[3]);
                        *(uint2*)(yp + vd0) = o; } }
        }
        __syncthreads();
    }
}
DEV float dpp_f(float x, const int ctrl) { return x; }
template <int CTRL> DEV float dppmov(float x) { return __builtin_bit_cast(float, __builtin_amdgcn_update_dpp(0, __builtin_bit_cast(int, x), CTRL, 0xf, 0xf, true)); }
DEV float sum16(float x) { x += dppmov<0xB1>(x); x += dppmov<0x4E>(x); x += dppmov<0x141>(x); x += dppmov<0x140>(x); return x; }
constexpr int RW_CH = 16, RW_BUF_F = 5120 + 256 + 4096, RW_BUFB = RW_BUF_F * 4;
struct RwRegs { u32x4_t r, k, kk, e, a, v; };
DEV void unpack8v(const u32x4_t w, float* f) { unpack8(make_uint4(w.x, w.y, w.z, w.w), f); }
DEV void rw_stage_load(const Params& P, RwRegs& g, int sl, int head, int dir, int qr, int ck, int t) {
    if (t < 128) { const int step = t >> 3, ch8 = (t & 7) * 8, sidx = ck * RW_CH + step;
        if (sidx < LSEQ) { const int p = dir ? LSEQ - 1 - sidx : sidx; const size_t ro = (size_t)row_of(sl, p) * 512 + head * 64 + ch8;
            g.r = *(const u32x4_t*)(slotp(P, 17) + ro); g.k = *(const u32x4_t*)(slotp(P, 18) + ro); g.kk = *(const u32x4_t*)(slotp(P, 20) + ro);
            g.e = *(const u32x4_t*)(slotp(P, 22 + dir) + ro); g.a = *(const u32x4_t*)(slotp(P, dir == 0 ? 24 : 13) + ro); } }
    if (t < 32) { const int tt = t, s2 = tt >> 1, r8 = (tt & 1) * 8, si2 = ck * RW_CH + s2;
        if (si2 < LSEQ) { const int p2 = dir ? LSEQ - 1 - si2 : si2; g.v = *(const u32x4_t*)(slotp(P, 19) + (size_t)row_of(sl, p2) * 512 + head * 64 + qr * 16 + r8); } }
}
DEV void rw_stage_write(const Params& P, int layer, unsigned char* buf, const RwRegs& g, int head, int ck, int t) {
    float* Rr = (float*)buf; float* Ww = Rr + 1024; float* Kd = Ww + 1024; float* Kk = Kd + 1024; float* Bb = Kk + 1024; float* Vs = Bb + 1024;
    if (t < 128) { const int step = t >> 3, ch8 = (t & 7) * 8, sidx = ck * RW_CH + step;
        if (sidx < LSEQ) {
            float r[8], k[8], kk[8], e[8], a[8];
            unpack8v(g.r, r); unpack8v(g.k, k); unpack8v(g.kk, kk); unpack8v(g.e, e); unpack8v(g.a, a);
            float ww[8], kd[8], bb[8];
#pragma unroll
            for (int j = 0; j < 8; ++j) { ww[j] = __expf(-e[j]); kd[j] = k[j] * (1.f + (a[j] - 1.f) * P.in[I_KA][layer * 512 + head * 64 + ch8 + j]); bb[j] = kk[j] * a[j]; }
            const int o = step * 64 + ch8;
            *(f32x4*)(Rr + o) = (f32x4){r[0], r[1], r[2], r[3]}; *(f32x4*)(Rr + o + 4) = (f32x4){r[4], r[5], r[6], r[7]};
            *(f32x4*)(Ww + o) = (f32x4){ww[0], ww[1], ww[2], ww[3]}; *(f32x4*)(Ww + o + 4) = (f32x4){ww[4], ww[5], ww[6], ww[7]};
            *(f32x4*)(Kd + o) = (f32x4){kd[0], kd[1], kd[2], kd[3]}; *(f32x4*)(Kd + o + 4) = (f32x4){kd[4], kd[5], kd[6], kd[7]};
            *(f32x4*)(Kk + o) = (f32x4){kk[0], kk[1], kk[2], kk[3]}; *(f32x4*)(Kk + o + 4) = (f32x4){kk[4], kk[5], kk[6], kk[7]};
            *(f32x4*)(Bb + o) = (f32x4){bb[0], bb[1], bb[2], bb[3]}; *(f32x4*)(Bb + o + 4) = (f32x4){bb[4], bb[5], bb[6], bb[7]};
        } }
    if (t < 32) { const int tt = t, s2 = tt >> 1, r8 = (tt & 1) * 8, si2 = ck * RW_CH + s2;
        if (si2 < LSEQ) { float v[8]; unpack8v(g.v, v);
            *(f32x4*)(Vs + s2 * 16 + r8) = (f32x4){v[0], v[1], v[2], v[3]}; *(f32x4*)(Vs + s2 * 16 + r8 + 4) = (f32x4){v[4], v[5], v[6], v[7]}; } }
}
DEV void rw_flush(const Params& P, const unsigned char* buf, int sl, int head, int dir, int qr, int ck, int t) {
    if (t >= 160 && t < 192) { const float* Op = (const float*)buf + 5376; const int tt = t - 160, s2 = tt >> 1, r8 = (tt & 1) * 8, sidx = ck * RW_CH + s2;
        if (sidx < LSEQ) { const int p = dir ? LSEQ - 1 - sidx : sidx; float o[8];
#pragma unroll
            for (int j = 0; j < 8; ++j) { const int row = r8 + j; const f32x4* q = (const f32x4*)(Op + s2 * 256 + (row >> 2) * 64 + (row & 3) * 16);
                const f32x4 a = q[0], b = q[1], c = q[2], d = q[3];
                o[j] = ((a[0] + a[1]) + (a[2] + a[3])) + ((b[0] + b[1]) + (b[2] + b[3])) + (((c[0] + c[1]) + (c[2] + c[3])) + ((d[0] + d[1]) + (d[2] + d[3]))); }
            *(uint4*)(slotp(P, 15 + dir) + (size_t)row_of(sl, p) * 512 + head * 64 + qr * 16 + r8) = pack8(o); } }
}
DEV void phase_rw_scan(const Params& P0, int layer, unsigned char* lds, int bid, int nb, int wv) {
    Params P = load_params(); asm volatile("" : "+s"(P.ws));
    const int tid = launder_tid(wv), lane = tid & 63, w = __builtin_amdgcn_readfirstlane(tid >> 6), li = lane & 15, rl = (w & 3) * 4 + (lane >> 4);
    constexpr int NCK = (LSEQ + RW_CH - 1) / RW_CH;
    typedef float f32x2 __attribute__((ext_vector_type(2)));
    for (int unit = bid; unit < 256; unit += nb) {
        const int sl = unit >> 6, head = (unit >> 3) & 7, dir = (unit >> 2) & 1, qr = unit & 3;
        f32x2 SA = (f32x2){0.f, 0.f}, SB = (f32x2){0.f, 0.f};
        RwRegs g; g.r = g.k = g.kk = g.e = g.a = g.v = (u32x4_t){0u, 0u, 0u, 0u};
        if (w >= 4) { rw_stage_load(P, g, sl, head, dir, qr, 0, tid - 256); rw_stage_write(P, layer, lds, g, head, 0, tid - 256); rw_stage_load(P, g, sl, head, dir, qr, 1, tid - 256); }
        __syncthreads();
#pragma unroll 1
        for (int ck = 0; ck < NCK; ++ck) {
            unsigned char* buf = lds + (ck & 1) * RW_BUFB;
            if (w >= 4) {
                if (ck + 1 < NCK) rw_stage_write(P, layer, lds + ((ck + 1) & 1) * RW_BUFB, g, head, ck + 1, tid - 256);
                if (ck + 2 < NCK) rw_stage_load(P, g, sl, head, dir, qr, ck + 2, tid - 256);
                if (ck > 0) rw_flush(P, lds + ((ck - 1) & 1) * RW_BUFB, sl, head, dir, qr, ck - 1, tid - 256);
            } else {
                const float* Rr = (const float*)buf + li * 4; const float* Vs = (const float*)buf + 5120 + rl; float* Op = (float*)buf + 5376 + w * 64 + lane;
                const int ns = (LSEQ - ck * RW_CH) < RW_CH ? (LSEQ - ck * RW_CH) : RW_CH;
                f32x4 rr = *(const f32x4*)(Rr), ww = *(const f32x4*)(Rr + 1024), kd = *(const f32x4*)(Rr + 2048), kk = *(const f32x4*)(Rr + 3072), bb = *(const f32x4*)(Rr + 4096); float vv = Vs[0];
#pragma unroll 2
                for (int i = 0; i < ns; ++i) {
                    const int in = i < RW_CH - 1 ? i + 1 : RW_CH - 1;
                    const f32x4 rr_n = *(const f32x4*)(Rr + in * 64), ww_n = *(const f32x4*)(Rr + 1024 + in * 64), kd_n = *(const f32x4*)(Rr + 2048 + in * 64);
                    const f32x4 kk_n = *(const f32x4*)(Rr + 3072 + in * 64), bb_n = *(const f32x4*)(Rr + 4096 + in * 64); const float vv_n = Vs[in * 16];
                    f32x2 p = SA * (f32x2){kk[0], kk[1]}; p = __builtin_elementwise_fma(SB, (f32x2){kk[2], kk[3]}, p);
                    const f32x2 vv2 = (f32x2){vv, vv};
                    const f32x2 ta = vv2 * (f32x2){kd[0], kd[1]}, tb = vv2 * (f32x2){kd[2], kd[3]};
                    const float sa = -sum16(p[0] + p[1]);
                    const f32x2 sa2 = (f32x2){sa, sa};
                    SA = __builtin_elementwise_fma(SA, (f32x2){ww[0], ww[1]}, __builtin_elementwise_fma(sa2, (f32x2){bb[0], bb[1]}, ta));
                    SB = __builtin_elementwise_fma(SB, (f32x2){ww[2], ww[3]}, __builtin_elementwise_fma(sa2, (f32x2){bb[2], bb[3]}, tb));
                    f32x2 q = SA * (f32x2){rr[0], rr[1]}; q = __builtin_elementwise_fma(SB, (f32x2){rr[2], rr[3]}, q);
                    Op[i * 256] = q[0] + q[1];
                    rr = rr_n; ww = ww_n; kd = kd_n; kk = kk_n; bb = bb_n; vv = vv_n;
                }
            }
            __syncthreads();
        }
        if (w >= 4) rw_flush(P, lds + ((NCK - 1) & 1) * RW_BUFB, sl, head, dir, qr, NCK - 1, tid - 256);
        __syncthreads();
    }
}
static_assert(LSEQ == 257 * 16, "chunked RWKV assumes whole 16-step chunks");
constexpr int RWC_REC = 8960, RWC_NCK = 257;
DEV unsigned char* rwc_rec(const Params& P, int dir, int idx) {
    const int gi = dir * 8224 + idx;
    if (gi < 1901) return (unsigned char*)slotp(P, 5) + (size_t)gi * RWC_REC;
    if (gi < 7606) return (unsigned char*)slotp(P, 7) + (size_t)(gi - 1901) * RWC_REC;
    if (gi < 9507) return (unsigned char*)slotp(P, 12) + (size_t)(gi - 7606) * RWC_REC;
    if (gi < 11408) return (unsigned char*)slotp(P, 21) + (size_t)(gi - 9507) * RWC_REC;
    return P.ws + WS_SLOTS + 25 * SLOT_B + (size_t)(gi - 11408) * RWC_REC; }
DEV int rwc_slot(int c) { return (((c >> 5) * 4 + ((c >> 2) & 3)) * 8) + ((c >> 4) & 1) * 4 + (c & 3); }
DEV void phase_rwc_pre(const Params& P0, int layer, unsigned char* lds, int bid, int nb, int wv) {
    Params P = load_params(); asm volatile("" : "+s"(P.ws));
    const int tid = launder_tid(wv), lane = tid & 63, w = __builtin_amdgcn_readfirstlane(tid >> 6), l15 = lane & 15, quad = lane >> 4;
    unsigned char* wl = lds + w * 15616;
    bf16_t* Bt = (bf16_t*)wl; bf16_t* Dt = Bt + 16 * 72; bf16_t* Ak = Dt + 16 * 72; bf16_t* Rt = Ak + 16 * 72;
    float* Mb = (float*)(wl + 9216); float* Md = Mb + 256; float* Gb = Md + 256; float* Gd = Gb + 256; float* Tm = Gd + 256; float* Nm = Tm + 256;
    const float ka = P.in[I_KA][layer * 512 + 0];  (void)ka;
    for (int unit2 = bid * 8 + w; unit2 < 2 * 32 * RWC_NCK; unit2 += nb * 8) {
        const int dir = unit2 >= 32 * RWC_NCK ? 1 : 0; const int unit = unit2 - dir * 32 * RWC_NCK;
        const int sh = unit / RWC_NCK, ck = unit - sh * RWC_NCK, sl = sh >> 3, head = sh & 7;
        const float kac = P.in[I_KA][layer * 512 + head * 64 + lane];
        float ak[16], bt[16], dt[16], rt[16];
        typedef const __attribute__((address_space(1))) unsigned short* gu16p;
        const gu16p pR = (gu16p)slotp(P, 17), pK = (gu16p)slotp(P, 18), pKK = (gu16p)slotp(P, 20), pE = (gu16p)slotp(P, 22 + dir), pA = (gu16p)slotp(P, dir == 0 ? 24 : 13);
        unsigned short r16[16], k16[16], q16[16], e16[16], a16[16];
#pragma unroll
        for (int t = 0; t < 16; ++t) {
            const int sidx = ck * 16 + t;
            const int p = dir ? LSEQ - 1 - sidx : sidx; const size_t ro = (size_t)row_of(sl, p) * 512 + head * 64 + lane;
            r16[t] = pR[ro]; k16[t] = pK[ro]; q16[t] = pKK[ro]; e16[t] = pE[ro]; a16[t] = pA[ro]; }
        float g = 1.f;
#pragma unroll
        for (int t = 0; t < 16; ++t) {
            const float r = bf2f(r16[t]), k = bf2f(k16[t]), kk = bf2f(q16[t]), e = bf2f(e16[t]), a = bf2f(a16[t]);
            const float wdec = __expf(-e), kd = k * (1.f + (a - 1.f) * kac), b = kk * a;
            ak[t] = g * kk; g *= wdec; const float gi = __builtin_amdgcn_rcpf(g); bt[t] = b * gi; dt[t] = kd * gi; rt[t] = g * r;
        }
        const float gC = g;
#pragma unroll
        for (int t = 0; t < 16; ++t) { Bt[t * 72 + lane] = (bf16_t)(pk2(bt[t], 0.f) & 0xffffu); Dt[t * 72 + lane] = (bf16_t)(pk2(dt[t], 0.f) & 0xffffu);
            Ak[t * 72 + lane] = (bf16_t)(pk2(ak[t], 0.f) & 0xffffu); Rt[t * 72 + lane] = (bf16_t)(pk2(rt[t], 0.f) & 0xffffu); }
        asm volatile("s_waitcnt lgkmcnt(0)" ::: "memory");
        {
            f32x4 mb = (f32x4){0.f, 0.f, 0.f, 0.f}, md = mb, gb = mb, gd = mb;
#pragma unroll
            for (int ks = 0; ks < 2; ++ks) {
                const bf16x8 fb = *(const bf16x8*)(Bt + l15 * 72 + ks * 32 + quad * 8), fd = *(const bf16x8*)(Dt + l15 * 72 + ks * 32 + quad * 8);
                const bf16x8 fa = *(const bf16x8*)(Ak + l15 * 72 + ks * 32 + quad * 8), fr = *(const bf16x8*)(Rt + l15 * 72 + ks * 32 + quad * 8);
                mb = mfma16(fb, fa, mb); md = mfma16(fd, fa, md); gb = mfma16(fb, fr, gb); gd = mfma16(fd, fr, gd); }
#pragma unroll
            for (int jj = 0; jj < 4; ++jj) { const int j = quad * 4 + jj, t = l15;
                Mb[j * 16 + t] = j < t ? mb[jj] : 0.f; Md[j * 16 + t] = j < t ? md[jj] : 0.f; Gb[j * 16 + t] = j <= t ? gb[jj] : 0.f; Gd[j * 16 + t] = j <= t ? gd[jj] : 0.f; }
        }
        asm volatile("s_waitcnt lgkmcnt(0)" ::: "memory");
        {
            float tc[16];
#pragma unroll
            for (int i = 15; i >= 0; --i) { float acc = (i == l15) ? 1.f : 0.f;
                float mr[16];
#pragma unroll
                for (int q4 = (i + 1) >> 2; q4 < 4; ++q4) { const f32x4 m4 = *(const f32x4*)(Mb + i * 16 + q4 * 4); mr[q4 * 4] = m4[0]; mr[q4 * 4 + 1] = m4[1]; mr[q4 * 4 + 2] = m4[2]; mr[q4 * 4 + 3] = m4[3]; }
#pragma unroll
                for (int l = i + 1; l < 16; ++l) acc -= mr[l] * tc[l];
                tc[i] = acc; }
            if (quad == 0) {
#pragma unroll
                for (int i = 0; i < 16; ++i) Tm[i * 16 + l15] = tc[i]; }
        }
        asm volatile("s_waitcnt lgkmcnt(0)" ::: "memory");
        {
            float n4[4] = {0.f, 0.f, 0.f, 0.f};
#pragma unroll
            for (int l = 0; l < 16; ++l) { const float tv = Tm[l * 16 + l15];
#pragma unroll
                for (int jj = 0; jj < 4; ++jj) n4[jj] += Md[(quad * 4 + jj) * 16 + l] * tv; }
#pragma unroll
            for (int jj = 0; jj < 4; ++jj) Nm[(quad * 4 + jj) * 16 + l15] = n4[jj];
        }
        asm volatile("s_waitcnt lgkmcnt(0)" ::: "memory");
        unsigned char* rec = rwc_rec(P, dir, unit);
        {
            float q4[4];
#pragma unroll
            for (int jj = 0; jj < 4; ++jj) q4[jj] = Gd[(quad * 4 + jj) * 16 + l15];
#pragma unroll
            for (int l = 0; l < 16; ++l) { const float gv = Gb[l * 16 + l15];
#pragma unroll
                for (int jj = 0; jj < 4; ++jj) q4[jj] -= Nm[(quad * 4 + jj) * 16 + l] * gv; }
            *(uint2*)((bf16_t*)(rec + 8192) + l15 * 16 + quad * 4) = make_uint2(pk2(q4[0], q4[1]), pk2(q4[2], q4[3]));
        }
        {
            float ap[16], rp[16], ps[16];
#pragma unroll
            for (int t = 0; t < 16; ++t) { ap[t] = 0.f; rp[t] = rt[t]; }
#pragma unroll
            for (int j = 0; j < 16; ++j) {
#pragma unroll
                for (int q4 = j >> 2; q4 < 4; ++q4) { const f32x4 r4 = *(const f32x4*)(Tm + j * 16 + q4 * 4);
#pragma unroll
                    for (int e = 0; e < 4; ++e) ap[q4 * 4 + e] += ak[j] * r4[e]; } }
#pragma unroll
            for (int j = 0; j < 16; ++j) {
#pragma unroll
                for (int q4 = j >> 2; q4 < 4; ++q4) { const f32x4 r4 = *(const f32x4*)(Gb + j * 16 + q4 * 4);
#pragma unroll
                    for (int e = 0; e < 4; ++e) rp[q4 * 4 + e] -= ap[j] * r4[e]; } }
#pragma unroll
            for (int j = 0; j < 16; ++j) { float acc = dt[j];
#pragma unroll
                for (int q4 = j >> 2; q4 < 4; ++q4) { const f32x4 r4 = *(const f32x4*)(Nm + j * 16 + q4 * 4);
#pragma unroll
                    for (int e = 0; e < 4; ++e) acc -= r4[e] * bt[q4 * 4 + e]; }
                ps[j] = acc * gC; }
            bf16_t* AP = (bf16_t*)rec; bf16_t* RP = AP + 1024; const int so = rwc_slot(lane);
#pragma unroll
            for (int t = 0; t < 16; ++t) { AP[t * 64 + so] = (bf16_t)(pk2(ap[t], 0.f) & 0xffffu); RP[t * 64 + so] = (bf16_t)(pk2(rp[t], 0.f) & 0xffffu); }
            float nb_[16];
#pragma unroll
            for (int t = 0; t < 16; ++t) nb_[t] = -bt[t] * gC;
            uint4* BP = (uint4*)(rec + 4096) + lane * 2; BP[0] = pack8(nb_); BP[1] = pack8(nb_ + 8);
            uint4* PP = (uint4*)(rec + 6144) + lane * 2; PP[0] = pack8(ps); PP[1] = pack8(ps + 8);
            ((float*)(rec + 8704))[lane] = gC;
        }
        asm volatile("s_waitcnt lgkmcnt(0)" ::: "memory");
    }
}
struct RwcRegs { u32x4_t a, b, c, v; };
DEV void rwc_load(const Params& P, RwcRegs& g, int sh, int dir, int ck, int t) {
    const unsigned char* rec = rwc_rec(P, dir, sh * RWC_NCK + ck);
    g.a = *(const u32x4_t*)(rec + (size_t)t * 16); g.b = *(const u32x4_t*)(rec + (size_t)(t + 256) * 16);
    if (t < 48) g.c = *(const u32x4_t*)(rec + (size_t)(t + 512) * 16);
    if (t < 128) { const int j = t >> 3, r8 = (t & 7) * 8, sidx = ck * 16 + j; const int sc = sidx < LSEQ ? sidx : LSEQ - 1; const int p = dir ? LSEQ - 1 - sc : sc;
        g.v = *(const u32x4_t*)(slotp(P, 19) + (size_t)row_of(sh >> 3, p) * 512 + (sh & 7) * 64 + r8); if (sidx >= LSEQ) g.v = (u32x4_t){0u, 0u, 0u, 0u}; }
}
DEV void rwc_store(unsigned char* buf, const RwcRegs& g, int t) {
    *(u32x4_t*)(buf + t * 16) = g.a; *(u32x4_t*)(buf + (t + 256) * 16) = g.b;
    if (t < 48) *(u32x4_t*)(buf + (t + 512) * 16) = g.c;
    if (t < 128) { bf16_t* VsT = (bf16_t*)(buf + RWC_REC); const int j = t >> 3, r8 = (t & 7) * 8;
        VsT[(r8 + 0) * 16 + j] = (bf16_t)(g.v.x & 0xffffu); VsT[(r8 + 1) * 16 + j] = (bf16_t)(g.v.x >> 16); VsT[(r8 + 2) * 16 + j] = (bf16_t)(g.v.y & 0xffffu); VsT[(r8 + 3) * 16 + j] = (bf16_t)(g.v.y >> 16);
        VsT[(r8 + 4) * 16 + j] = (bf16_t)(g.v.z & 0xffffu); VsT[(r8 + 5) * 16 + j] = (bf16_t)(g.v.z >> 16); VsT[(r8 + 6) * 16 + j] = (bf16_t)(g.v.w & 0xffffu); VsT[(r8 + 7) * 16 + j] = (bf16_t)(g.v.w >> 16); }
}
DEV void phase_rwc_scan(const Params& P0, unsigned char* lds, int bid, int nb, int wv) {
    Params P = load_params(); asm volatile("" : "+s"(P.ws));
    const int tid = launder_tid(wv), lane = tid & 63, w = __builtin_amdgcn_readfirstlane(tid >> 6), l15 = lane & 15, quad = lane >> 4;
    constexpr int BUFB = RWC_REC + 2048;
    for (int u2 = bid; u2 < 64; u2 += nb) {
        const int sh = u2 & 31, dir = u2 >> 5; const int sl = sh >> 3, head = sh & 7;
        f32x4 ST[4];
#pragma unroll
        for (int ct = 0; ct < 4; ++ct) ST[ct] = (f32x4){0.f, 0.f, 0.f, 0.f};
        RwcRegs g; g.a = g.b = g.c = g.v = (u32x4_t){0u, 0u, 0u, 0u};
        if (w >= 4) { rwc_load(P, g, sh, dir, 0, tid - 256); rwc_store(lds, g, tid - 256); rwc_load(P, g, sh, dir, 1, tid - 256); }
        __syncthreads();
#pragma unroll 1
        for (int ck = 0; ck < RWC_NCK; ++ck) {
            const unsigned char* buf = lds + (ck & 1) * BUFB;
            if (w >= 4) {
                if (ck + 1 < RWC_NCK) rwc_store(lds + ((ck + 1) & 1) * BUFB, g, tid - 256);
                if (ck + 2 < RWC_NCK) rwc_load(P, g, sh, dir, ck + 2, tid - 256);
            } else {
                const bf16_t* AP = (const bf16_t*)buf; const bf16_t* RP = AP + 1024; const bf16_t* BP = (const bf16_t*)(buf + 4096); const bf16_t* PP = (const bf16_t*)(buf + 6144);
                const bf16_t* QP = (const bf16_t*)(buf + 8192); const float* GC = (const float*)(buf + 8704); const bf16_t* VsT = (const bf16_t*)(buf + RWC_REC);
                const u32x4_t z4 = (u32x4_t){0u, 0u, 0u, 0u};
                u32x4_t sb0, sb1;
                sb0.x = pk2(ST[0][0], ST[0][1]); sb0.y = pk2(ST[0][2], ST[0][3]); sb0.z = pk2(ST[1][0], ST[1][1]); sb0.w = pk2(ST[1][2], ST[1][3]);
                sb1.x = pk2(ST[2][0], ST[2][1]); sb1.y = pk2(ST[2][2], ST[2][3]); sb1.z = pk2(ST[3][0], ST[3][1]); sb1.w = pk2(ST[3][2], ST[3][3]);
                const bf16x8 SB0 = __builtin_bit_cast(bf16x8, sb0), SB1 = __builtin_bit_cast(bf16x8, sb1);
                const bf16x8 a0 = *(const bf16x8*)(AP + l15 * 64 + (0 * 4 + quad) * 8), a1 = *(const bf16x8*)(AP + l15 * 64 + (1 * 4 + quad) * 8);
                const bf16x8 r0 = *(const bf16x8*)(RP + l15 * 64 + (0 * 4 + quad) * 8), r1 = *(const bf16x8*)(RP + l15 * 64 + (1 * 4 + quad) * 8);
                const u32x4_t vq = quad < 2 ? *(const u32x4_t*)(VsT + (w * 16 + l15) * 16 + quad * 8) : z4;
                const u32x4_t qq = quad < 2 ? *(const u32x4_t*)(QP + l15 * 16 + quad * 8) : z4;
                const bf16x8 VB = __builtin_bit_cast(bf16x8, vq), QA = __builtin_bit_cast(bf16x8, qq);
                f32x4 Wt = (f32x4){0.f, 0.f, 0.f, 0.f}, Ot = Wt;
                Wt = mfma16(a0, SB0, Wt); Wt = mfma16(a1, SB1, Wt);
                Ot = mfma16(r0, SB0, Ot); Ot = mfma16(r1, SB1, Ot); Ot = mfma16(QA, VB, Ot);
                u32x4_t wb; wb.x = pk2(Wt[0], Wt[1]); wb.y = pk2(Wt[2], Wt[3]); wb.z = 0u; wb.w = 0u;
                const bf16x8 WB = __builtin_bit_cast(bf16x8, wb);
#pragma unroll
                for (int ct = 0; ct < 4; ++ct) {
                    const f32x4 gc = *(const f32x4*)(GC + ct * 16 + quad * 4);
                    const uint2 bq = *(const uint2*)(BP + (ct * 16 + l15) * 16 + quad * 4);
                    u32x4_t ba; ba.x = bq.x; ba.y = bq.y; ba.z = 0u; ba.w = 0u;
                    const u32x4_t pq = quad < 2 ? *(const u32x4_t*)(PP + (ct * 16 + l15) * 16 + quad * 8) : z4;
                    f32x4 acc = ST[ct] * gc;
                    acc = mfma16(__builtin_bit_cast(bf16x8, ba), WB, acc);
                    acc = mfma16(__builtin_bit_cast(bf16x8, pq), VB, acc);
                    ST[ct] = acc;
                }
                bf16_t* Oo = slotp(P, 15 + dir);
#pragma unroll
                for (int jj = 0; jj < 4; ++jj) { const int sidx = ck * 16 + quad * 4 + jj;
                    if (sidx < LSEQ) { const int p = dir ? LSEQ - 1 - sidx : sidx; Oo[(size_t)row_of(sl, p) * 512 + head * 64 + w * 16 + l15] = (bf16_t)(pk2(Ot[jj], 0.f) & 0xffffu); } }
            }
            __syncthreads();
        }
    }
}

#define LAS __attribute__((address_space(3)))
#define XB_TMO      128
#define XB_XCNT(j)  (256  + 64 * (j))
#define XB_XSUB(j)  (1280 + 64 * (j))
#define XB_XGEN(j)  (2304 + 64 * (j))
#define XB_TOP      3328
#define XB_TOPGEN   3392
#define XCD_BAR_WORDS 3456
#define XB_SPIN_CAP (1u << 18)

__device__ __forceinline__ unsigned xb_ld(unsigned* p)              { return __hip_atomic_load(p, __ATOMIC_RELAXED, __HIP_MEMORY_SCOPE_AGENT); }
__device__ __forceinline__ unsigned xb_add(unsigned* p, unsigned v) { return __hip_atomic_fetch_add(p, v, __ATOMIC_RELAXED, __HIP_MEMORY_SCOPE_AGENT); }
__device__ __forceinline__ unsigned xb_xcc_id() { return (unsigned)__builtin_amdgcn_s_getreg((3 << 11) | 20) & 0xFu; }
#define XB_SPIN(cond, bar) do { unsigned _sp = 0; while (cond) { __builtin_amdgcn_s_sleep(1); \
    if ((++_sp & 255u) == 0u) { if (xb_ld(&(bar)[XB_TMO])) break; if (_sp > XB_SPIN_CAP) { atomicAdd(&(bar)[XB_TMO], 1u); break; } } } } while (0)

struct XcdBarrier {
    unsigned* bar; unsigned x;
    volatile LAS unsigned* st;
};

__device__ __forceinline__ XcdBarrier xcd_barrier_post(unsigned* bar, volatile LAS unsigned* st, int wv) {
    XcdBarrier b; b.bar = bar; b.x = xb_xcc_id(); b.st = st;
    if (launder_tid(wv) == 0) (void)xb_add(&bar[XB_XCNT(b.x)], 1u);
    return b;
}
__device__ __forceinline__ void xcd_barrier_complete(unsigned* bar, unsigned x, unsigned& nloc, unsigned& nx) {
    const unsigned G = gridDim.x * gridDim.y * gridDim.z;
    unsigned sum, cnt, mine, sp = 0u;
    for (;;) {
        sum = 0u; cnt = 0u; mine = 0u;
#pragma unroll
        for (unsigned j = 0; j < 16; ++j) { const unsigned c = xb_ld(&bar[XB_XCNT(j)]); sum += c; cnt += (c > 0u) ? 1u : 0u; mine = (j == x) ? c : mine; }
        if (sum == G) break;
        __builtin_amdgcn_s_sleep(1);
        if ((++sp & 255u) == 0u) { if (xb_ld(&bar[XB_TMO])) break; if (sp > XB_SPIN_CAP) { atomicAdd(&bar[XB_TMO], 1u); break; } }
    }
    nloc = mine > 0u ? mine : 1u; nx = cnt > 0u ? cnt : 1u;
}

__device__ __forceinline__ void xcd_barrier(const XcdBarrier& b, int wv) {
    asm volatile("s_waitcnt vmcnt(0)" ::: "memory");
    __syncthreads();
    if (launder_tid(wv) == 0) {
        unsigned* bar = b.bar;
        __builtin_amdgcn_s_waitcnt(0);
        unsigned nloc = b.st[0], nx = b.st[1];
        if (nloc == 0u) { xcd_barrier_complete(bar, b.x, nloc, nx); b.st[0] = nloc; b.st[1] = nx; }
        const unsigned old = xb_add(&bar[XB_XSUB(b.x)], 1u);
        const unsigned gen = old / nloc;
        if (old + 1u == (gen + 1u) * nloc) {
            __builtin_amdgcn_fence(__ATOMIC_RELEASE, "agent");
            asm volatile("s_waitcnt vmcnt(0)" ::: "memory");
            const unsigned og = xb_add(&bar[XB_TOP], 1u);
            const unsigned tg = og / nx;
            if (og + 1u == (tg + 1u) * nx) xb_add(&bar[XB_TOPGEN], 1u);
            else XB_SPIN(xb_ld(&bar[XB_TOPGEN]) == tg, bar);
            __builtin_amdgcn_fence(__ATOMIC_ACQUIRE, "agent");
            xb_add(&bar[XB_XGEN(b.x)], 1u);
            asm volatile("s_waitcnt vmcnt(0)" ::: "memory");
        } else {
            XB_SPIN(xb_ld(&bar[XB_XGEN(b.x)]) == gen, bar);
            __builtin_amdgcn_fence(__ATOMIC_ACQUIRE, "agent");
            asm volatile("s_waitcnt vmcnt(0)" ::: "memory");
        }
    }
    __syncthreads();
}

__global__ void __launch_bounds__(512) mega_fwd(Params P) {
    extern __shared__ __attribute__((aligned(16))) unsigned char lds[];
    cg::grid_group grid = cg::this_grid();
    const int bid = blockIdx.x, nb = gridDim.x; const int wv = __builtin_amdgcn_readfirstlane(threadIdx.x >> 6);
    volatile LAS unsigned* MISC = (volatile LAS unsigned*)((LAS unsigned char*)lds + 131072 + 256);
    if (threadIdx.x < 4) MISC[threadIdx.x] = 0u;
    __syncthreads();
    XcdBarrier xbar;
    { Params Pb = load_params(); xbar = xcd_barrier_post((unsigned*)Pb.ws, MISC, wv); }
#define GSYNC() xcd_barrier(xbar, wv)
    PG8_LAS unsigned char* ldsl = (PG8_LAS unsigned char*)lds;
#pragma unroll 1
    for (int layer_ = 0; layer_ < 2; ++layer_) {
        phase_weights(P, lsd(layer_), lds, bid, nb, wv);
        grid.sync();
#pragma unroll 1
        for (int g_ = 0; g_ < NGRP; ++g_) {
            #define Mpost ((lsd(layer_) == 0 && lsd(g_) == 2) ? TGP : TREAL)
#define NVALID ((lsd(layer_) == 0 && lsd(g_) == 2) ? TG + 128 : TG)
            phase_rmsnorm(P, lsd(g_), lsd(layer_) == 0, I_NMIX, lsd(layer_), TGP, NVALID, bid, nb, wv);
            if (PROBE == 5) { phase_rmsnorm(P, lsd(g_), lsd(layer_) == 0, I_NMIX, lsd(layer_), TGP, NVALID, bid, nb, wv); }
            GSYNC();
            if (PROBE == 6) { for (int q_ = 0; q_ < 15; ++q_) GSYNC(); }
            for (int rep_ = 0; rep_ < (PROBE == 3 ? 2 : 1); ++rep_)
            { Params Pl = load_params(); asm volatile("" : "+s"(Pl.ws)); pg8::bf16_t* W = (pg8::bf16_t*)(Pl.ws + WS_W); pg8::Gemm gm{slotp(Pl, 0), W + WO_IN, TGP, 7680, 1024, 0, 0}; pg8::StaticOrder S; S.init(TGP, 7680, nb, bid);
              pg8::EpiBf<0> E{slotp(Pl, 2), 512, SLOT_E};
              pg8::gemm_phase<pg8::EpiBf<0>, pg8::StaticOrder, true, true>(ldsl, gm, S, E, wv); }
            GSYNC();
            phase_da_prep(P, lsd(layer_), bid, nb, wv);
            phase_hg1(P, lsd(layer_), lds, bid, nb, wv);
            if (PROBE == 4) { phase_hg1(P, lsd(layer_), lds, bid, nb, wv); }
            GSYNC();
            phase_hg2(P, bid, nb, wv);
            GSYNC();
            phase_hg3(P, lsd(layer_), lds, bid, nb, wv);
            GSYNC();
            phase_conv(P, lsd(layer_), bid, nb, wv);
            if (PROBE == 5) { phase_conv(P, lsd(layer_), bid, nb, wv); }
            phase_vtrans(P, lds, bid, nb, wv);
            if (PROBE == 5) { phase_vtrans(P, lds, bid, nb, wv); }
            phase_rw_prep(P, lsd(layer_), bid, nb, wv);
            if (PROBE == 5) { phase_rw_prep(P, lsd(layer_), bid, nb, wv); }
            GSYNC();
            { Params Pl = load_params(); asm volatile("" : "+s"(Pl.ws)); pg8::bf16_t* W = (pg8::bf16_t*)(Pl.ws + WS_W); pg8::Gemm gm{slotp(Pl, 21), W + WO_LR, TGP, 2560, 384, 0, 0}; pg8::StaticOrder S; S.init(TGP, 2560, nb, bid);
              pg8::EpiLR E{slotp(Pl, 22), slotp(Pl, 23), slotp(Pl, 24), slotp(Pl, 13), slotp(Pl, 14), Pl.in[I_W0] + lsd(layer_) * 1024, Pl.in[I_A0] + lsd(layer_) * 1024};
              pg8::gemm_phase<pg8::EpiLR, pg8::StaticOrder, true, true>(ldsl, gm, S, E, wv); }
            GSYNC();
            phase_rwc_pre(P, lsd(layer_), lds, bid, nb, wv);
            GSYNC();
            if (nb >= 128) {
                if (bid < 64) { phase_rwc_scan(P, lds, bid, nb, wv); __syncthreads(); phase_attn(P, lsd(layer_), lds, bid, 1 << 20, wv); }
                else phase_attn(P, lsd(layer_), lds, 64 + (bid - 64), nb - 64, wv);
            } else { phase_rwc_scan(P, lds, bid, nb, wv); __syncthreads(); phase_attn(P, lsd(layer_), lds, bid, nb, wv); }
            GSYNC();
            phase_rw_post(P, lsd(layer_), lsd(g_), lsd(layer_) == 0 ? TG : TREAL, bid, nb, wv);
            if (PROBE == 5) { phase_rw_post(P, lsd(layer_), lsd(g_), lsd(layer_) == 0 ? TG : TREAL, bid, nb, wv); }
            GSYNC();
            { Params Pl = load_params(); asm volatile("" : "+s"(Pl.ws)); pg8::bf16_t* W = (pg8::bf16_t*)(Pl.ws + WS_W); pg8::Gemm gm{slotp(Pl, 2), W + WO_BP, Mpost, 4096, 512, 4, SLOT_B}; pg8::StaticOrder S; S.init(Mpost, 4096, nb, bid);
              pg8::EpiBf<0> E{slotp(Pl, 6), 4096, 0};
              pg8::gemm_phase<pg8::EpiBf<0>, pg8::StaticOrder, true, true>(ldsl, gm, S, E, wv); }
            GSYNC();
            { Params Pl = load_params(); asm volatile("" : "+s"(Pl.ws)); pg8::bf16_t* W = (pg8::bf16_t*)(Pl.ws + WS_W); pg8::Gemm gm{slotp(Pl, 0), W + WO_G, Mpost, 4096, 1024, 0, 0}; pg8::StaticOrder S; S.init(Mpost, 4096, nb, bid);
              pg8::EpiGate E{slotp(Pl, 6), slotp(Pl, 14)};
              pg8::gemm_phase<pg8::EpiGate, pg8::StaticOrder, true, true>(ldsl, gm, S, E, wv); }
            GSYNC();
            { Params Pl = load_params(); asm volatile("" : "+s"(Pl.ws)); pg8::bf16_t* W = (pg8::bf16_t*)(Pl.ws + WS_W); pg8::Gemm gm{slotp(Pl, 14), W + WO_OUT, Mpost, 1024, 1024, 0, 0}; pg8::StaticOrder S; S.init(Mpost, 1024, nb, bid);
              pg8::EpiResid E{lsd(layer_) == 0 ? x_in_row(Pl, lsd(g_), 0) : (const float*)x_cur_row(Pl, lsd(g_), 0), lsd(layer_) == 0 ? Pl.in[I_META] : (const float*)nullptr, x_cur_row(Pl, lsd(g_), 0), (float*)(Pl.ws + WS_XMETA), lsd(g_), NVALID};
              pg8::gemm_phase<pg8::EpiResid, pg8::StaticOrder, true, true>(ldsl, gm, S, E, wv); }
            GSYNC();
            phase_rmsnorm(P, lsd(g_), false, I_NMLP, lsd(layer_), Mpost, NVALID, bid, nb, wv);
            if (PROBE == 5) { phase_rmsnorm(P, lsd(g_), false, I_NMLP, lsd(layer_), Mpost, NVALID, bid, nb, wv); }
            GSYNC();
            for (int rep_ = 0; rep_ < (PROBE == 7 ? 2 : 1); ++rep_)
            { Params Pl = load_params(); asm volatile("" : "+s"(Pl.ws)); pg8::bf16_t* W = (pg8::bf16_t*)(Pl.ws + WS_W); pg8::Gemm gm{slotp(Pl, 0), W + WO_1, Mpost, 4096, 1024, 0, 0}; pg8::StaticOrder S; S.init(Mpost, 4096, nb, bid);
              pg8::EpiBf<1> E{slotp(Pl, 6), 4096, 0};
              pg8::gemm_phase<pg8::EpiBf<1>, pg8::StaticOrder, true, true>(ldsl, gm, S, E, wv); }
            GSYNC();
            { Params Pl = load_params(); asm volatile("" : "+s"(Pl.ws)); pg8::bf16_t* W = (pg8::bf16_t*)(Pl.ws + WS_W); pg8::Gemm gm{slotp(Pl, 6), W + WO_2, Mpost, 1024, 4096, 0, 0}; pg8::StaticOrder S; S.init(Mpost, 1024, nb, bid);
              pg8::EpiResid E{(const float*)x_cur_row(Pl, lsd(g_), 0), (const float*)nullptr, x_cur_row(Pl, lsd(g_), 0), (float*)(Pl.ws + WS_XMETA), lsd(g_), NVALID};
              pg8::gemm_phase<pg8::EpiResid, pg8::StaticOrder, true, true>(ldsl, gm, S, E, wv); }
            GSYNC();
        }
    }
}

extern "C" void kernel_launch(void* const* d_in, const int* in_sizes, int n_in, void* d_out, int out_size, void* d_ws, size_t ws_size, hipStream_t stream) {
    static int grid = 0;
    if (grid == 0) {
        if (n_in != 29 || ws_size < WS_NEED) { fprintf(stderr, "kernel_launch: need 29 inputs and %zu bytes of workspace; got %d, %zu\n", (size_t)WS_NEED, n_in, ws_size); grid = -1; return; }
        int dev = 0, cus = 0, per_cu = 0;
        if (hipGetDevice(&dev) != hipSuccess || hipDeviceGetAttribute(&cus, hipDeviceAttributeMultiprocessorCount, dev) != hipSuccess) { grid = -1; return; }
        if (hipFuncSetAttribute((const void*)mega_fwd, hipFuncAttributeMaxDynamicSharedMemorySize, LDS_BYTES) != hipSuccess) { fprintf(stderr, "kernel_launch: hipFuncSetAttribute failed\n"); grid = -1; return; }
        if (hipOccupancyMaxActiveBlocksPerMultiprocessor(&per_cu, (const void*)mega_fwd, 512, LDS_BYTES) != hipSuccess || per_cu < 1) { fprintf(stderr, "kernel_launch: occupancy query says %d\n", per_cu); per_cu = 1; }
        (void)hipGetLastError();
        grid = cus;
    }
    if (grid < 0) return;
    if (hipMemsetAsync(d_ws, 0, 16384, stream) != hipSuccess) { fprintf(stderr, "kernel_launch: memset failed\n"); return; }
    Params p{};
    for (int i = 0; i < 29; ++i) p.in[i] = (const float*)d_in[i];
    p.out = (float*)d_out; p.ws = (unsigned char*)d_ws;
    void* args[] = {&p};
    hipError_t e = hipLaunchCooperativeKernel((const void*)mega_fwd, dim3(grid), dim3(512), args, LDS_BYTES, stream);
    if (e != hipSuccess) fprintf(stderr, "kernel_launch: cooperative launch failed: %s (grid %d)\n", hipGetErrorString(e), grid);
}
```

Measured before the change: 11.36 ms.

## Store HGRN chunk states in bf16, use global address space, rebalance attention units

The HGRN inter-chunk state buffer changes from fp32 to bf16. The chunk kernel packs the MFMA outputs (with swapped operands so each lane writes contiguous columns), the scan reads and writes packed bf16, and the consumer copies the values directly without converting. Many pointers are cast to the global address space so the compiler can emit global loads instead of flat ones. The RWKV chunk loop hoists its LDS operand loads ahead of the MFMAs. Attention work units are now assigned explicitly, up to three per block, to balance the split with the RWKV scan blocks. Keeping the scan state in bf16 loses precision in the recurrence carries.

After: 11.09 ms. -2.4%, faster.

```diff
diff --git a/kernel.hip b/kernel.hip
--- a/kernel.hip
+++ b/kernel.hip
@@ -261,12 +261,15 @@
 constexpr int LDS_BYTES = 140 * 1024;
 enum { I_XP = 0, I_XS, I_META, I_NMIX, I_WIN, I_LBL, I_ONORM, I_CONV, I_QN, I_KN, I_LAM, I_SUBLN, I_MU, I_W0, I_W2, I_A0, I_A2, I_G2, I_KK, I_KA, I_RK, I_LNG, I_LNB, I_WG, I_BP, I_WOUT, I_NMLP, I_W1, I_W2M };
 struct Params { const float* in[29]; float* out; unsigned char* ws; };
+#define GPTR(T, p) ((T*)(__attribute__((address_space(1))) T*)(p))
 typedef const __attribute__((address_space(4))) Params* KParamsPtr;
+typedef unsigned u32x4g_t __attribute__((ext_vector_type(4)));
+#define GLD16(p) (*(const __attribute__((address_space(1))) u32x4g_t*)(p))
 DEV KParamsPtr kparams() { KParamsPtr p = (KParamsPtr)__builtin_amdgcn_kernarg_segment_ptr(); asm volatile("" : "+s"(p)); return p; }
 DEV Params load_params() { KParamsPtr p = kparams(); Params r;
 #pragma unroll
-    for (int i = 0; i < 29; ++i) r.in[i] = p->in[i];
-    r.out = p->out; r.ws = p->ws; return r; }
+    for (int i = 0; i < 29; ++i) r.in[i] = GPTR(const float, p->in[i]);
+    r.out = GPTR(float, p->out); r.ws = p->ws; return r; }
 DEV unsigned zero_u() { unsigned z = 0u; asm volatile("" : "+v"(z)); return z; }
 
 #define ROWPRO const int tid_ = launder_tid(wv); const int lane = tid_ & 63; const int gw = bid * 8 + __builtin_amdgcn_readfirstlane(tid_ >> 6); const int ngw = nb * 8;
@@ -276,7 +279,7 @@
     f[0] = __uint_as_float(w.x << 16); f[1] = __uint_as_float(w.x & 0xffff0000u); f[2] = __uint_as_float(w.y << 16); f[3] = __uint_as_float(w.y & 0xffff0000u);
     f[4] = __uint_as_float(w.z << 16); f[5] = __uint_as_float(w.z & 0xffff0000u); f[6] = __uint_as_float(w.w << 16); f[7] = __uint_as_float(w.w & 0xffff0000u); }
 DEV uint4 pack8(const float* f) { uint4 o; o.x = pk2(f[0], f[1]); o.y = pk2(f[2], f[3]); o.z = pk2(f[4], f[5]); o.w = pk2(f[6], f[7]); return o; }
-DEV bf16_t* slotp(const Params& P, int s) { return (bf16_t*)(P.ws + WS_SLOTS + (size_t)s * SLOT_B); }
+DEV bf16_t* slotp(const Params& P, int s) { return GPTR(bf16_t, P.ws + WS_SLOTS + (size_t)s * SLOT_B); }
 DEV int row_of(int sl, int p) { return p >= 16 ? sl * 4096 + p - 16 : TREAL + sl * 16 + p; }
 DEV void pos_of(int r, int& sl, int& p) { if (r < TREAL) { sl = r >> 12; p = (r & 4095) + 16; } else { const int m = r - TREAL; sl = m >> 4; p = m & 15; } }
 DEV float wave_sum(float v) {
@@ -292,7 +295,7 @@
 DEV float* x_cur_row(const Params& P, int g, int r) {
     if (r < TREAL) return P.out + ((size_t)g * TREAL + r) * 1024;
     const int m = r - TREAL;
-    return (float*)(P.ws + WS_XMETA) + (size_t)(m < 64 ? g * 64 + m : ((m >> 6) - 1) * 64 + (m & 63)) * 1024; }
+    return GPTR(float, P.ws + WS_XMETA) + (size_t)(m < 64 ? g * 64 + m : ((m >> 6) - 1) * 64 + (m & 63)) * 1024; }
 
 DEV int gate_row(int n) { const int br = n >> 10, c = n & 1023, pn = c >> 6, oc = c & 63, wc = oc >> 4, fq = (oc >> 2) & 3, i = oc & 3; return pn * 256 + (br >> 1) * 128 + wc * 32 + fq * 8 + (br & 1) * 4 + i; }
 template <int MODE> DEV void wt_items(const float* __restrict__ W, int K, int N, bf16_t* WT, int row_off, float* scr, int gw, int ngw, int lane) {
@@ -316,7 +319,7 @@
     const int tid = launder_tid(wv), lane = tid & 63, w = __builtin_amdgcn_readfirstlane(tid >> 6);
     const int gtid = bid * 512 + tid, gth = nb * 512, gw = bid * 8 + w, ngw = nb * 8;
     float* scr = (float*)(lds + w * 8448);
-    bf16_t* W = (bf16_t*)(P.ws + WS_W);
+    bf16_t* W = GPTR(bf16_t, P.ws + WS_W);
     wt_items<0>(P.in[I_WIN] + (size_t)layer * 1024 * 7552, 1024, 7552, W + WO_IN, 0, scr, gw, ngw, lane);
     for (int it = gtid; it < 128 * 128; it += gth) { const unsigned z = zero_u(); *(uint4*)(W + WO_IN + (size_t)7552 * 1024 + (size_t)it * 8) = make_uint4(z, z, z, z); }
     wt_items<1>(P.in[I_WG] + (size_t)layer * 1024 * 4096, 1024, 4096, W + WO_G, 0, scr, gw, ngw, lane);
@@ -502,13 +505,13 @@
         const uint4 yv = pack8(y);
         *((uint4*)(slotp(P, 5) + (size_t)r * 512) + lane) = yv;
         if (layer == 0 && g < 2 && r >= TREAL) {
-            bf16_t* sd = (bf16_t*)(P.ws + WS_SIDE) + (size_t)g * 4 * 64 * 512 + (size_t)(r - TREAL) * 512;
+            bf16_t* sd = GPTR(bf16_t, P.ws + WS_SIDE) + (size_t)g * 4 * 64 * 512 + (size_t)(r - TREAL) * 512;
 #pragma unroll
             for (int k = 0; k < 3; ++k) *((uint4*)(sd + (size_t)k * 64 * 512) + lane) = *((const uint4*)(slotp(P, 2 + k) + (size_t)r * 512) + lane);
             *((uint4*)(sd + (size_t)3 * 64 * 512) + lane) = yv; }
     }
     if (layer == 0 && g == 2) {
-        for (int m2 = gw; m2 < 128; m2 += ngw) { const bf16_t* sd = (const bf16_t*)(P.ws + WS_SIDE) + (size_t)(m2 >> 6) * 4 * 64 * 512 + (size_t)(m2 & 63) * 512;
+        for (int m2 = gw; m2 < 128; m2 += ngw) { const bf16_t* sd = GPTR(const bf16_t, P.ws + WS_SIDE) + (size_t)(m2 >> 6) * 4 * 64 * 512 + (size_t)(m2 & 63) * 512;
 #pragma unroll
             for (int k = 0; k < 4; ++k) *((uint4*)(slotp(P, 2 + k) + (size_t)(TG + m2) * 512) + lane) = *((const uint4*)(sd + (size_t)k * 64 * 512) + lane); }
     }
@@ -549,7 +552,7 @@
 DEV void phase_hg1(const Params& P0, int layer, unsigned char* lds, int bid, int nb, int wv) {
     Params P = load_params(); asm volatile("" : "+s"(P.ws));
     float* Lb = (float*)lds; bf16_t* KlT = (bf16_t*)(lds + 32768); bf16_t* VT = (bf16_t*)(lds + 32768 + 18432); float* Bt = (float*)(lds + 69632); float* Seg = (float*)(lds + 70656);
-    float* X = (float*)slotp(P, 17); float* DC = (float*)(P.ws + WS_DECAY);
+    bf16_t* X = slotp(P, 17); float* DC = GPTR(float, P.ws + WS_DECAY);
     const int tid = launder_tid(wv), lane = tid & 63, w = __builtin_amdgcn_readfirstlane(tid >> 6), j = tid >> 3, c0 = (tid & 7) * 16, l15 = lane & 15, quad = lane >> 4;
     for (int unit = bid; unit < 32 * 65; unit += nb) {
         const int chain = unit / 65, c = unit - chain * 65, sl = chain >> 3, head = (chain >> 1) & 3, dir = chain & 1;
@@ -582,34 +585,33 @@
 #pragma unroll
         for (int ks = 0; ks < 2; ++ks) { const bf16x8 a = *(const bf16x8*)(VT + (w * 16 + l15) * 72 + ks * 32 + quad * 8);
 #pragma unroll
-            for (int ct = 0; ct < 8; ++ct) { const bf16x8 b = *(const bf16x8*)(KlT + (ct * 16 + l15) * 72 + ks * 32 + quad * 8); acc[ct] = mfma16(a, b, acc[ct]); } }
-        float* xo = X + (size_t)(chain * 65 + c) * 16384;
-#pragma unroll
-        for (int ct = 0; ct < 8; ++ct)
-#pragma unroll
-            for (int jj = 0; jj < 4; ++jj) xo[(w * 16 + quad * 4 + jj) * 128 + ct * 16 + l15] = acc[ct][jj];
+            for (int ct = 0; ct < 8; ++ct) { const bf16x8 b = *(const bf16x8*)(KlT + (ct * 16 + l15) * 72 + ks * 32 + quad * 8); acc[ct] = mfma16(b, a, acc[ct]); } }
+        bf16_t* xo = X + (size_t)(chain * 65 + c) * 16384;
+#pragma unroll
+        for (int ct = 0; ct < 8; ++ct) *(uint2*)(xo + (w * 16 + l15) * 128 + ct * 16 + quad * 4) = make_uint2(pk2(acc[ct][0], acc[ct][1]), pk2(acc[ct][2], acc[ct][3]));
         __syncthreads();
     }
 }
 DEV void phase_hg2(const Params& P0, int bid, int nb, int wv) {
     Params P = load_params(); asm volatile("" : "+s"(P.ws));
     const int gtid = bid * 512 + launder_tid(wv), gth = nb * 512;
-    f32x4* X = (f32x4*)slotp(P, 17); const f32x4* DC = (const f32x4*)(P.ws + WS_DECAY);
+    uint2* X = (uint2*)slotp(P, 17); const f32x4* DC = GPTR(const f32x4, P.ws + WS_DECAY);
     for (int e = gtid; e < 32 * 4096; e += gth) {
         const int chain = e >> 12, e4 = e & 4095, dir = chain & 1;
         f32x4 S = (f32x4){0.f, 0.f, 0.f, 0.f};
 #pragma unroll 5
         for (int step = 0; step < 65; ++step) { const int c = dir ? 64 - step : step;
             const size_t idx = (size_t)(chain * 65 + c) * 4096 + e4;
-            const f32x4 kv = X[idx]; const f32x4 dc = DC[(size_t)(chain * 65 + c) * 32 + (e4 & 31)];
-            X[idx] = S; S = dc * S + kv; }
+            const uint2 kvw = X[idx]; const f32x4 dc = DC[(size_t)(chain * 65 + c) * 32 + (e4 & 31)];
+            const f32x4 kv = (f32x4){__uint_as_float(kvw.x << 16), __uint_as_float(kvw.x & 0xffff0000u), __uint_as_float(kvw.y << 16), __uint_as_float(kvw.y & 0xffff0000u)};
+            X[idx] = make_uint2(pk2(S[0], S[1]), pk2(S[2], S[3])); S = dc * S + kv; }
     }
 }
 DEV void phase_hg3(const Params& P0, int layer, unsigned char* lds, int bid, int nb, int wv) {
     Params P = load_params(); asm volatile("" : "+s"(P.ws));
     float* Lb = (float*)lds; bf16_t* Qs = (bf16_t*)(lds + 32768); bf16_t* Ks = (bf16_t*)(lds + 50176); bf16_t* Am = (bf16_t*)(lds + 67584);
     bf16_t* VT = (bf16_t*)(lds + 76800); bf16_t* Sb = (bf16_t*)(lds + 95232); float* Bt = (float*)(lds + 130048); float* Seg = (float*)(lds + 132096); float* Ost = (float*)lds;
-    const float* X = (const float*)slotp(P, 17);
+    const bf16_t* X = slotp(P, 17);
     const int tid = launder_tid(wv), lane = tid & 63, w = __builtin_amdgcn_readfirstlane(tid >> 6), j = tid >> 3, c0 = (tid & 7) * 16, l15 = lane & 15, quad = lane >> 4;
     const int tt = w >> 1, st0 = (w & 1) * 2, vt0 = (w & 1) * 4;
     const int cfirst = layer == 0 ? 0 : 1;
@@ -655,10 +657,9 @@
                 *(uint4*)(Ks + j * 136 + c0) = pack8(ks); *(uint4*)(Ks + j * 136 + c0 + 8) = pack8(ks + 8);
             }
             {
-                const int chain = sl * 8 + head * 2 + dir; const f32x4* xs = (const f32x4*)(X + (size_t)(chain * 65 + c) * 16384 + (size_t)(tid >> 2) * 128 + (tid & 3) * 32);
-#pragma unroll
-                for (int i = 0; i < 4; ++i) { const f32x4 a = xs[2 * i], b = xs[2 * i + 1]; uint4 o; o.x = pk2(a[0], a[1]); o.y = pk2(a[2], a[3]); o.z = pk2(b[0], b[1]); o.w = pk2(b[2], b[3]);
-                    *(uint4*)(Sb + (tid >> 2) * 136 + (tid & 3) * 32 + i * 8) = o; }
+                const int chain = sl * 8 + head * 2 + dir; const uint4* xs = (const uint4*)(X + (size_t)(chain * 65 + c) * 16384 + (size_t)(tid >> 2) * 128 + (tid & 3) * 32);
+#pragma unroll
+                for (int i = 0; i < 4; ++i) *(uint4*)(Sb + (tid >> 2) * 136 + (tid & 3) * 32 + i * 8) = xs[i];
             }
             __syncthreads();
             {
@@ -737,10 +738,10 @@
 struct AttnStage { u32x4_t k0, k1, v0, v1; };
 DEV void attn_stage_load(const Params& P, int sl, int head, int kt, int tid, AttnStage& st) {
     const bf16_t* Kg = slotp(P, 11); const bf16_t* VTg = slotp(P, 6);
-    { const int ci = tid, krow = ci >> 4, kc = ci & 15; const int p = kt * 64 + krow; const int r = p < LSEQ ? row_of(sl, p) : 0; st.k0 = *(const u32x4_t*)(Kg + (size_t)r * 512 + head * 128 + kc * 8); }
-    { const int ci = tid + 512, krow = ci >> 4, kc = ci & 15; const int p = kt * 64 + krow; const int r = p < LSEQ ? row_of(sl, p) : 0; st.k1 = *(const u32x4_t*)(Kg + (size_t)r * 512 + head * 128 + kc * 8); }
-    { const int vi = tid, vrow = vi >> 3, vc = vi & 7; st.v0 = *(const u32x4_t*)(VTg + (size_t)(sl * 512 + head * 128 + vrow) * 4160 + kt * 64 + vc * 8); }
-    { const int vi = tid + 512, vrow = vi >> 3, vc = vi & 7; st.v1 = *(const u32x4_t*)(VTg + (size_t)(sl * 512 + head * 128 + vrow) * 4160 + kt * 64 + vc * 8); }
+    { const int ci = tid, krow = ci >> 4, kc = ci & 15; const int p = kt * 64 + krow; const int r = p < LSEQ ? row_of(sl, p) : 0; st.k0 = GLD16(Kg + (size_t)r * 512 + head * 128 + kc * 8); }
+    { const int ci = tid + 512, krow = ci >> 4, kc = ci & 15; const int p = kt * 64 + krow; const int r = p < LSEQ ? row_of(sl, p) : 0; st.k1 = GLD16(Kg + (size_t)r * 512 + head * 128 + kc * 8); }
+    { const int vi = tid, vrow = vi >> 3, vc = vi & 7; st.v0 = GLD16(VTg + (size_t)(sl * 512 + head * 128 + vrow) * 4160 + kt * 64 + vc * 8); }
+    { const int vi = tid + 512, vrow = vi >> 3, vc = vi & 7; st.v1 = GLD16(VTg + (size_t)(sl * 512 + head * 128 + vrow) * 4160 + kt * 64 + vc * 8); }
 }
 DEV void attn_stage_store(unsigned char* buf, int tid, const AttnStage& st) {
     bf16_t* Kt = (bf16_t*)buf; bf16_t* Vt = (bf16_t*)(buf + 17408);
@@ -749,7 +750,7 @@
     { const int vi = tid, vrow = vi >> 3, vc = vi & 7; *(u32x4_t*)(Vt + vrow * 72 + vc * 8) = st.v0; }
     { const int vi = tid + 512, vrow = vi >> 3, vc = vi & 7; *(u32x4_t*)(Vt + vrow * 72 + vc * 8) = st.v1; }
 }
-DEV void phase_attn(const Params& P0, int layer, unsigned char* lds, int ufirst, int ustride, int wv) {
+DEV void phase_attn(const Params& P0, int layer, unsigned char* lds, int ua, int ub, int uc, int wv) {
     Params P = load_params(); asm volatile("" : "+s"(P.ws));
     const int tid = launder_tid(wv), lane = tid & 63, w = __builtin_amdgcn_readfirstlane(tid >> 6), map = w >> 2, qsub = w & 3, qi = lane & 31, hi = lane >> 5;
     const float lam_init = layer == 0 ? 0.2f : 0.35550906759096934f;
@@ -757,15 +758,17 @@
     { const float* lp = P.in[I_LAM] + (size_t)layer * 256; float s1 = 0.f, s2 = 0.f;
       for (int i = 0; i < 64; ++i) { s1 += lp[i] * lp[64 + i]; s2 += lp[128 + i] * lp[192 + i]; }
       lam = __expf(s1) - __expf(s2) + lam_init; }
-    const int nqb = layer == 0 ? 33 : 32;
     float* Ex = (float*)lds;
-    for (int unit = ufirst; unit < 16 * nqb; unit += ustride) {
-        const int sh = unit / nqb, qb = unit - sh * nqb, sl = sh >> 2, head = sh & 3;
+#pragma unroll 1
+    for (int ui = 0; ui < 3; ++ui) {
+        const int unit = ui == 0 ? ua : (ui == 1 ? ub : uc);
+        if (unit < 0) continue;
+        const int sh = unit < 512 ? (unit >> 5) : unit - 512, qb = unit < 512 ? (unit & 31) : 32, sl = sh >> 2, head = sh & 3;
         const int qrow0 = qb < 32 ? sl * 4096 + qb * 128 : TREAL + sl * 16; const int nvalid = qb < 32 ? 128 : 16;
         bf16x8 Qf[4];
         { const bf16_t* qp = slotp(P, 10) + (size_t)(qrow0 + qsub * 32 + qi) * 512 + head * 128 + map * 64 + hi * 8;
 #pragma unroll
-          for (int ds = 0; ds < 4; ++ds) Qf[ds] = *(const bf16x8*)(qp + ds * 16); }
+          for (int ds = 0; ds < 4; ++ds) Qf[ds] = __builtin_bit_cast(bf16x8, GLD16(qp + ds * 16)); }
         AttnStage st;
         attn_stage_load(P, sl, head, 0, tid, st); attn_stage_store(lds, tid, st); attn_stage_load(P, sl, head, 1, tid, st);
         __syncthreads();
@@ -946,7 +949,7 @@
     if (gi < 7606) return (unsigned char*)slotp(P, 7) + (size_t)(gi - 1901) * RWC_REC;
     if (gi < 9507) return (unsigned char*)slotp(P, 12) + (size_t)(gi - 7606) * RWC_REC;
     if (gi < 11408) return (unsigned char*)slotp(P, 21) + (size_t)(gi - 9507) * RWC_REC;
-    return P.ws + WS_SLOTS + 25 * SLOT_B + (size_t)(gi - 11408) * RWC_REC; }
+    return GPTR(unsigned char, P.ws + WS_SLOTS + 25 * SLOT_B + (size_t)(gi - 11408) * RWC_REC); }
 DEV int rwc_slot(int c) { return (((c >> 5) * 4 + ((c >> 2) & 3)) * 8) + ((c >> 4) & 1) * 4 + (c & 3); }
 DEV void phase_rwc_pre(const Params& P0, int layer, unsigned char* lds, int bid, int nb, int wv) {
     Params P = load_params(); asm volatile("" : "+s"(P.ws));
@@ -1067,10 +1070,10 @@
 struct RwcRegs { u32x4_t a, b, c, v; };
 DEV void rwc_load(const Params& P, RwcRegs& g, int sh, int dir, int ck, int t) {
     const unsigned char* rec = rwc_rec(P, dir, sh * RWC_NCK + ck);
-    g.a = *(const u32x4_t*)(rec + (size_t)t * 16); g.b = *(const u32x4_t*)(rec + (size_t)(t + 256) * 16);
-    if (t < 48) g.c = *(const u32x4_t*)(rec + (size_t)(t + 512) * 16);
+    g.a = GLD16(rec + (size_t)t * 16); g.b = GLD16(rec + (size_t)(t + 256) * 16);
+    if (t < 48) g.c = GLD16(rec + (size_t)(t + 512) * 16);
     if (t < 128) { const int j = t >> 3, r8 = (t & 7) * 8, sidx = ck * 16 + j; const int sc = sidx < LSEQ ? sidx : LSEQ - 1; const int p = dir ? LSEQ - 1 - sc : sc;
-        g.v = *(const u32x4_t*)(slotp(P, 19) + (size_t)row_of(sh >> 3, p) * 512 + (sh & 7) * 64 + r8); if (sidx >= LSEQ) g.v = (u32x4_t){0u, 0u, 0u, 0u}; }
+        g.v = GLD16(slotp(P, 19) + (size_t)row_of(sh >> 3, p) * 512 + (sh & 7) * 64 + r8); if (sidx >= LSEQ) g.v = (u32x4_t){0u, 0u, 0u, 0u}; }
 }
 DEV void rwc_store(unsigned char* buf, const RwcRegs& g, int t) {
     *(u32x4_t*)(buf + t * 16) = g.a; *(u32x4_t*)(buf + (t + 256) * 16) = g.b;
@@ -1109,6 +1112,10 @@
                 const bf16x8 r0 = *(const bf16x8*)(RP + l15 * 64 + (0 * 4 + quad) * 8), r1 = *(const bf16x8*)(RP + l15 * 64 + (1 * 4 + quad) * 8);
                 const u32x4_t vq = quad < 2 ? *(const u32x4_t*)(VsT + (w * 16 + l15) * 16 + quad * 8) : z4;
                 const u32x4_t qq = quad < 2 ? *(const u32x4_t*)(QP + l15 * 16 + quad * 8) : z4;
+                f32x4 gcv[4]; uint2 bqv[4]; u32x4_t pqv[4];
+#pragma unroll
+                for (int ct = 0; ct < 4; ++ct) { gcv[ct] = *(const f32x4*)(GC + ct * 16 + quad * 4); bqv[ct] = *(const uint2*)(BP + (ct * 16 + l15) * 16 + quad * 4);
+                    pqv[ct] = quad < 2 ? *(const u32x4_t*)(PP + (ct * 16 + l15) * 16 + quad * 8) : z4; }
                 const bf16x8 VB = __builtin_bit_cast(bf16x8, vq), QA = __builtin_bit_cast(bf16x8, qq);
                 f32x4 Wt = (f32x4){0.f, 0.f, 0.f, 0.f}, Ot = Wt;
                 Wt = mfma16(a0, SB0, Wt); Wt = mfma16(a1, SB1, Wt);
@@ -1117,19 +1124,16 @@
                 const bf16x8 WB = __builtin_bit_cast(bf16x8, wb);
 #pragma unroll
                 for (int ct = 0; ct < 4; ++ct) {
-                    const f32x4 gc = *(const f32x4*)(GC + ct * 16 + quad * 4);
-                    const uint2 bq = *(const uint2*)(BP + (ct * 16 + l15) * 16 + quad * 4);
-                    u32x4_t ba; ba.x = bq.x; ba.y = bq.y; ba.z = 0u; ba.w = 0u;
-                    const u32x4_t pq = quad < 2 ? *(const u32x4_t*)(PP + (ct * 16 + l15) * 16 + quad * 8) : z4;
-                    f32x4 acc = ST[ct] * gc;
+                    u32x4_t ba; ba.x = bqv[ct].x; ba.y = bqv[ct].y; ba.z = 0u; ba.w = 0u;
+                    f32x4 acc = ST[ct] * gcv[ct];
                     acc = mfma16(__builtin_bit_cast(bf16x8, ba), WB, acc);
-                    acc = mfma16(__builtin_bit_cast(bf16x8, pq), VB, acc);
+                    acc = mfma16(__builtin_bit_cast(bf16x8, pqv[ct]), VB, acc);
                     ST[ct] = acc;
                 }
                 bf16_t* Oo = slotp(P, 15 + dir);
 #pragma unroll
                 for (int jj = 0; jj < 4; ++jj) { const int sidx = ck * 16 + quad * 4 + jj;
-                    if (sidx < LSEQ) { const int p = dir ? LSEQ - 1 - sidx : sidx; Oo[(size_t)row_of(sl, p) * 512 + head * 64 + w * 16 + l15] = (bf16_t)(pk2(Ot[jj], 0.f) & 0xffffu); } }
+                    if (sidx < LSEQ) { const int p = dir ? LSEQ - 1 - sidx : sidx; ((__attribute__((address_space(1))) bf16_t*)Oo)[(size_t)row_of(sl, p) * 512 + head * 64 + w * 16 + l15] = (bf16_t)(pk2(Ot[jj], 0.f) & 0xffffu); } }
             }
             __syncthreads();
         }
@@ -1254,10 +1258,14 @@
             GSYNC();
             phase_rwc_pre(P, lsd(layer_), lds, bid, nb, wv);
             GSYNC();
-            if (nb >= 128) {
-                if (bid < 64) { phase_rwc_scan(P, lds, bid, nb, wv); __syncthreads(); phase_attn(P, lsd(layer_), lds, bid, 1 << 20, wv); }
-                else phase_attn(P, lsd(layer_), lds, 64 + (bid - 64), nb - 64, wv);
-            } else { phase_rwc_scan(P, lds, bid, nb, wv); __syncthreads(); phase_attn(P, lsd(layer_), lds, bid, nb, wv); }
+            if (nb == 256) {
+                const int nun = lsd(layer_) == 0 ? 528 : 512;
+                if (bid < 64) { phase_rwc_scan(P, lds, bid, nb, wv); __syncthreads(); phase_attn(P, lsd(layer_), lds, bid, -1, -1, wv); }
+                else { const int bq = bid - 64; phase_attn(P, lsd(layer_), lds, 64 + bq, 256 + bq, (448 + bq < nun) ? 448 + bq : -1, wv); }
+            } else {
+                phase_rwc_scan(P, lds, bid, nb, wv); __syncthreads();
+                for (int u = bid; u < (lsd(layer_) == 0 ? 528 : 512); u += nb) phase_attn(P, lsd(layer_), lds, u, -1, -1, wv);
+            }
             GSYNC();
             phase_rw_post(P, lsd(layer_), lsd(g_), lsd(layer_) == 0 ? TG : TREAL, bid, nb, wv);
             if (PROBE == 5) { phase_rw_post(P, lsd(layer_), lsd(g_), lsd(layer_) == 0 ? TG : TREAL, bid, nb, wv); }
@@ -1271,7 +1279,7 @@
               pg8::gemm_phase<pg8::EpiGate, pg8::StaticOrder, true, true>(ldsl, gm, S, E, wv); }
             GSYNC();
             { Params Pl = load_params(); asm volatile("" : "+s"(Pl.ws)); pg8::bf16_t* W = (pg8::bf16_t*)(Pl.ws + WS_W); pg8::Gemm gm{slotp(Pl, 14), W + WO_OUT, Mpost, 1024, 1024, 0, 0}; pg8::StaticOrder S; S.init(Mpost, 1024, nb, bid);
-              pg8::EpiResid E{lsd(layer_) == 0 ? x_in_row(Pl, lsd(g_), 0) : (const float*)x_cur_row(Pl, lsd(g_), 0), lsd(layer_) == 0 ? Pl.in[I_META] : (const float*)nullptr, x_cur_row(Pl, lsd(g_), 0), (float*)(Pl.ws + WS_XMETA), lsd(g_), NVALID};
+              pg8::EpiResid E{lsd(layer_) == 0 ? x_in_row(Pl, lsd(g_), 0) : (const float*)x_cur_row(Pl, lsd(g_), 0), lsd(layer_) == 0 ? Pl.in[I_META] : (const float*)nullptr, x_cur_row(Pl, lsd(g_), 0), GPTR(float, Pl.ws + WS_XMETA), lsd(g_), NVALID};
               pg8::gemm_phase<pg8::EpiResid, pg8::StaticOrder, true, true>(ldsl, gm, S, E, wv); }
             GSYNC();
             phase_rmsnorm(P, lsd(g_), false, I_NMLP, lsd(layer_), Mpost, NVALID, bid, nb, wv);
@@ -1283,7 +1291,7 @@
               pg8::gemm_phase<pg8::EpiBf<1>, pg8::StaticOrder, true, true>(ldsl, gm, S, E, wv); }
             GSYNC();
             { Params Pl = load_params(); asm volatile("" : "+s"(Pl.ws)); pg8::bf16_t* W = (pg8::bf16_t*)(Pl.ws + WS_W); pg8::Gemm gm{slotp(Pl, 6), W + WO_2, Mpost, 1024, 4096, 0, 0}; pg8::StaticOrder S; S.init(Mpost, 1024, nb, bid);
-              pg8::EpiResid E{(const float*)x_cur_row(Pl, lsd(g_), 0), (const float*)nullptr, x_cur_row(Pl, lsd(g_), 0), (float*)(Pl.ws + WS_XMETA), lsd(g_), NVALID};
+              pg8::EpiResid E{(const float*)x_cur_row(Pl, lsd(g_), 0), (const float*)nullptr, x_cur_row(Pl, lsd(g_), 0), GPTR(float, Pl.ws + WS_XMETA), lsd(g_), NVALID};
               pg8::gemm_phase<pg8::EpiResid, pg8::StaticOrder, true, true>(ldsl, gm, S, E, wv); }
             GSYNC();
         }
```
